# Kernel optimization log

Hardware: AMD Instinct MI355X
Metric: run time of the kernel (lower is better)

## Reference

```python
"""Hybrid autoregressive decoder trunk: DEPTH post-norm (DeepNorm) layers.

Each layer (a = ALPHA = (2*DEPTH)^(1/4)):
  x <- LN(a*x + 0.5*SwiGLU_1(x))                              macaron half-step FFN
  x <- LN(a*x + W_out [RG-LRU | GLA | ConformerConv](x W_in))  parallel head groups
  x <- LN(a*x + CrossAttn(x, mem))                            4-head memory read
  x <- LN(a*x + 0.5*SwiGLU_2(x))                              macaron half-step FFN
All token mixers are causal over positions.
Inputs: x (BATCH, SEQ, D_MODEL), mem (BATCH, MEM_LEN, D_MODEL), per-layer weights
stacked on a leading DEPTH axis. Output: (BATCH, SEQ, D_MODEL).
"""
import jax, jax.numpy as jnp
from jax import lax

D_MODEL = 1024
BATCH = 8
SEQ = 2048
DEPTH = 4

MEM_LEN = 256
D_FF = ((8 * D_MODEL // 3 + 255) // 256) * 256
D_MIX = D_MODEL
W_A = 3 * D_MIX // 8
W_B = 3 * D_MIX // 8
W_C = D_MIX - W_A - W_B
RG_BLOCK = 64
RG_HEADS = W_A // RG_BLOCK
RG_CONV_K = 4
RG_C = 8.0
GLA_HEADS = 4
GLA_DV = W_B // GLA_HEADS
GLA_DK = GLA_DV // 2
GLA_RANK = 16
GLA_TAU = 16.0
GLA_CHUNK = 64
CONV_K = 31
CONV_GROUPS = 4
XA_HEADS = 4
XA_HEAD_DIM = D_MODEL // XA_HEADS
ALPHA = (2.0 * DEPTH) ** 0.25
BETA = (8.0 * DEPTH) ** -0.25
EPS = 1e-5
SPLIT_SIZES = (W_A, W_A, GLA_HEADS * GLA_DK, GLA_HEADS * GLA_DK, W_B, W_B, GLA_RANK, 2 * W_C)
N_IN_COLS = 2 * W_A + 2 * GLA_HEADS * GLA_DK + 2 * W_B + GLA_RANK + 2 * W_C


def layer_norm(x, g, b):
    xf = x.astype(jnp.float32)
    mu = jnp.mean(xf, axis=-1, keepdims=True)
    var = jnp.mean(jnp.square(xf - mu), axis=-1, keepdims=True)
    y = (xf - mu) * lax.rsqrt(var + EPS)
    return (y * g + b).astype(x.dtype)


def swiglu(x, w_in, w_out):
    gate, up = jnp.split(x @ w_in, 2, axis=-1)
    return (jax.nn.silu(gate) * up) @ w_out


def causal_dwconv(x, w, b):
    k, c = w.shape
    y = lax.conv_general_dilated(x, w[:, None, :].astype(x.dtype), window_strides=(1,),
                                 padding=[(k - 1, 0)],
                                 dimension_numbers=("NWC", "WIO", "NWC"),
                                 feature_group_count=c)
    return y + b


def split_cols(h):
    idx = []
    acc = 0
    for s in SPLIT_SIZES[:-1]:
        acc += s
        idx.append(acc)
    return jnp.split(h, idx, axis=-1)


def _lin_combine(left, right):
    a1, b1 = left
    a2, b2 = right
    return a1 * a2, a2 * b1 + b2


def rglru_group(xa, ya, conv_w, conv_b, w_r, b_r, w_i, b_i, lam):
    bsz, s, w = xa.shape
    xc = causal_dwconv(xa, conv_w, conv_b)
    xh = xc.reshape(bsz, s, RG_HEADS, RG_BLOCK)
    r = jax.nn.sigmoid(jnp.einsum("bshi,hij->bshj", xh, w_r).reshape(bsz, s, w) + b_r)
    i = jax.nn.sigmoid(jnp.einsum("bshi,hij->bshj", xh, w_i).reshape(bsz, s, w) + b_i)
    log_a = -RG_C * r.astype(jnp.float32) * jax.nn.softplus(-lam.astype(jnp.float32))
    a = jnp.exp(log_a)
    u = jnp.sqrt(-jnp.expm1(2.0 * log_a)) * (i * xc).astype(jnp.float32)
    _, h = lax.associative_scan(_lin_combine, (a, u), axis=1)
    return (h * jax.nn.gelu(ya.astype(jnp.float32))).astype(xa.dtype)


def gla_chunked(q, k, v, log_alpha):
    bsz, s, h, dk = q.shape
    dv = v.shape[-1]
    n = s // GLA_CHUNK
    q = (q * (dk ** -0.5)).reshape(bsz, n, GLA_CHUNK, h, dk)
    k = k.reshape(bsz, n, GLA_CHUNK, h, dk)
    v = v.reshape(bsz, n, GLA_CHUNK, h, dv)
    bcum = jnp.cumsum(log_alpha.reshape(bsz, n, GLA_CHUNK, h, dk), axis=2)
    b_last = bcum[:, :, -1:]
    q_dec = q * jnp.exp(bcum)
    k_inv = k * jnp.exp(-bcum)
    scores = jnp.einsum("bnihd,bnjhd->bnhij", q_dec, k_inv)
    causal = jnp.tril(jnp.ones((GLA_CHUNK, GLA_CHUNK), dtype=bool))
    scores = jnp.where(causal, scores, 0.0)
    o_intra = jnp.einsum("bnhij,bnjhe->bnihe", scores, v)
    k_tail = k * jnp.exp(b_last - bcum)
    u = jnp.einsum("bnchd,bnche->bnhde", k_tail, v)
    decay = jnp.exp(b_last[:, :, 0])

    def step(state, inp):
        dec, inc = inp
        return dec[..., None] * state + inc, state

    init = jnp.zeros((bsz, h, dk, dv), jnp.float32)
    _, s_prev = lax.scan(step, init, (jnp.moveaxis(decay, 1, 0), jnp.moveaxis(u, 1, 0)))
    s_prev = jnp.moveaxis(s_prev, 0, 1)
    o_inter = jnp.einsum("bnihd,bnhde->bnihe", q_dec, s_prev)
    return (o_intra + o_inter).reshape(bsz, s, h, dv)


def gla_group(q, k, v, g, lr, w_gate, b_gate, norm_g):
    bsz, s, _ = q.shape
    f32 = jnp.float32
    gate_pre = (lr @ w_gate + b_gate).astype(f32)
    log_alpha = (jax.nn.log_sigmoid(gate_pre) / GLA_TAU).reshape(bsz, s, GLA_HEADS, GLA_DK)
    o = gla_chunked(q.astype(f32).reshape(bsz, s, GLA_HEADS, GLA_DK),
                    k.astype(f32).reshape(bsz, s, GLA_HEADS, GLA_DK),
                    v.astype(f32).reshape(bsz, s, GLA_HEADS, GLA_DV), log_alpha)
    o = o * lax.rsqrt(jnp.mean(jnp.square(o), axis=-1, keepdims=True) + EPS) * norm_g
    o = o.reshape(bsz, s, W_B) * jax.nn.silu(g.astype(f32))
    return o.astype(q.dtype)


def conformer_conv_group(c, dw_w, dw_b, gn_g, gn_b):
    bsz, s, _ = c.shape
    a, gate = jnp.split(c, 2, axis=-1)
    u = causal_dwconv(a * jax.nn.sigmoid(gate), dw_w, dw_b)
    uf = u.astype(jnp.float32).reshape(bsz, s, CONV_GROUPS, W_C // CONV_GROUPS)
    mu = jnp.mean(uf, axis=-1, keepdims=True)
    var = jnp.mean(jnp.square(uf - mu), axis=-1, keepdims=True)
    un = ((uf - mu) * lax.rsqrt(var + EPS)).reshape(bsz, s, W_C) * gn_g + gn_b
    return jax.nn.silu(un).astype(c.dtype)


def hybrid_mixer(x, w_in, rg_conv_w, rg_conv_b, rg_w_r, rg_b_r, rg_w_i, rg_b_i, rg_lambda,
                 gla_w_gate, gla_b_gate, gla_norm_g, cv_dw_w, cv_dw_b, cv_gn_g, cv_gn_b, w_out):
    xa, ya, q, k, v, g, lr, c = split_cols(x @ w_in)
    out_a = rglru_group(xa, ya, rg_conv_w, rg_conv_b, rg_w_r, rg_b_r, rg_w_i, rg_b_i, rg_lambda)
    out_b = gla_group(q, k, v, g, lr, gla_w_gate, gla_b_gate, gla_norm_g)
    out_c = conformer_conv_group(c, cv_dw_w, cv_dw_b, cv_gn_g, cv_gn_b)
    return jnp.concatenate([out_a, out_b, out_c], axis=-1) @ w_out


def memory_cross_attn(x, mem, w_q, w_kv, w_o):
    bsz, s, _ = x.shape
    m = mem.shape[1]
    q = (x @ w_q).reshape(bsz, s, XA_HEADS, XA_HEAD_DIM)
    k, v = jnp.split(mem @ w_kv, 2, axis=-1)
    k = k.reshape(bsz, m, XA_HEADS, XA_HEAD_DIM)
    v = v.reshape(bsz, m, XA_HEADS, XA_HEAD_DIM)
    scores = jnp.einsum("bshd,bmhd->bhsm", q, k).astype(jnp.float32) * (XA_HEAD_DIM ** -0.5)
    p = jax.nn.softmax(scores, axis=-1).astype(x.dtype)
    o = jnp.einsum("bhsm,bmhd->bshd", p, v).reshape(bsz, s, D_MODEL)
    return o @ w_o


def setup_inputs(seed: int = 0) -> dict:
    key = jax.random.key(seed)
    ks = iter(jax.random.split(key, 64))

    def nrm(shape, scale):
        return jax.random.normal(next(ks), shape, jnp.float32) * scale

    def gain(shape):
        return 1.0 + nrm(shape, 0.02)

    L = DEPTH
    u = jax.random.uniform(next(ks), (L, W_A), jnp.float32, minval=0.9, maxval=0.999)
    s_a = u ** (1.0 / RG_C)
    rg_lambda = jnp.log(s_a) - jnp.log1p(-s_a)
    xa_w_kv = jnp.concatenate([nrm((L, D_MODEL, D_MODEL), D_MODEL ** -0.5),
                               nrm((L, D_MODEL, D_MODEL), BETA * D_MODEL ** -0.5)], axis=-1)
    return {
        "x": nrm((BATCH, SEQ, D_MODEL), 1.0),
        "mem": nrm((BATCH, MEM_LEN, D_MODEL), 1.0),
        "ffn1_w_in": nrm((L, D_MODEL, 2 * D_FF), D_MODEL ** -0.5),
        "ffn1_w_out": nrm((L, D_FF, D_MODEL), BETA * D_FF ** -0.5),
        "ln1_g": gain((L, D_MODEL)),
        "ln1_b": nrm((L, D_MODEL), 0.02),
        "mix_w_in": nrm((L, D_MODEL, N_IN_COLS), D_MODEL ** -0.5),
        "rg_conv_w": nrm((L, RG_CONV_K, W_A), RG_CONV_K ** -0.5),
        "rg_conv_b": nrm((L, W_A), 0.01),
        "rg_w_r": nrm((L, RG_HEADS, RG_BLOCK, RG_BLOCK), RG_BLOCK ** -0.5),
        "rg_b_r": nrm((L, W_A), 0.01),
        "rg_w_i": nrm((L, RG_HEADS, RG_BLOCK, RG_BLOCK), RG_BLOCK ** -0.5),
        "rg_b_i": nrm((L, W_A), 0.01),
        "rg_lambda": rg_lambda,
        "gla_w_gate": nrm((L, GLA_RANK, GLA_HEADS * GLA_DK), GLA_RANK ** -0.5),
        "gla_b_gate": nrm((L, GLA_HEADS * GLA_DK), 0.01),
        "gla_norm_g": gain((L, GLA_DV)),
        "cv_dw_w": nrm((L, CONV_K, W_C), CONV_K ** -0.5),
        "cv_dw_b": nrm((L, W_C), 0.01),
        "cv_gn_g": gain((L, W_C)),
        "cv_gn_b": nrm((L, W_C), 0.02),
        "mix_w_out": nrm((L, D_MIX, D_MODEL), BETA * D_MIX ** -0.5),
        "ln2_g": gain((L, D_MODEL)),
        "ln2_b": nrm((L, D_MODEL), 0.02),
        "xa_w_q": nrm((L, D_MODEL, D_MODEL), D_MODEL ** -0.5),
        "xa_w_kv": xa_w_kv,
        "xa_w_o": nrm((L, D_MODEL, D_MODEL), BETA * D_MODEL ** -0.5),
        "ln3_g": gain((L, D_MODEL)),
        "ln3_b": nrm((L, D_MODEL), 0.02),
        "ffn2_w_in": nrm((L, D_MODEL, 2 * D_FF), D_MODEL ** -0.5),
        "ffn2_w_out": nrm((L, D_FF, D_MODEL), BETA * D_FF ** -0.5),
        "ln4_g": gain((L, D_MODEL)),
        "ln4_b": nrm((L, D_MODEL), 0.02),
    }


def reference(x, mem, ffn1_w_in, ffn1_w_out, ln1_g, ln1_b, mix_w_in, rg_conv_w, rg_conv_b,
              rg_w_r, rg_b_r, rg_w_i, rg_b_i, rg_lambda, gla_w_gate, gla_b_gate, gla_norm_g,
              cv_dw_w, cv_dw_b, cv_gn_g, cv_gn_b, mix_w_out, ln2_g, ln2_b, xa_w_q, xa_w_kv,
              xa_w_o, ln3_g, ln3_b, ffn2_w_in, ffn2_w_out, ln4_g, ln4_b):
    for l in range(DEPTH):
        x = layer_norm(ALPHA * x + 0.5 * swiglu(x, ffn1_w_in[l], ffn1_w_out[l]), ln1_g[l], ln1_b[l])
        mix = hybrid_mixer(x, mix_w_in[l], rg_conv_w[l], rg_conv_b[l], rg_w_r[l], rg_b_r[l],
                           rg_w_i[l], rg_b_i[l], rg_lambda[l], gla_w_gate[l], gla_b_gate[l],
                           gla_norm_g[l], cv_dw_w[l], cv_dw_b[l], cv_gn_g[l], cv_gn_b[l],
                           mix_w_out[l])
        x = layer_norm(ALPHA * x + mix, ln2_g[l], ln2_b[l])
        x = layer_norm(ALPHA * x + memory_cross_attn(x, mem, xa_w_q[l], xa_w_kv[l], xa_w_o[l]),
                       ln3_g[l], ln3_b[l])
        x = layer_norm(ALPHA * x + 0.5 * swiglu(x, ffn2_w_in[l], ffn2_w_out[l]), ln4_g[l], ln4_b[l])
    return x
```

## Files before the change

### kernel.hip

```cpp
#include <hip/hip_runtime.h>
#include <hip/hip_cooperative_groups.h>
#include <cstdio>
#include <cstdint>
namespace cg = cooperative_groups;

#define LAS __attribute__((address_space(3)))
typedef unsigned short bf16_t;
typedef short bf16x8 __attribute__((ext_vector_type(8)));
typedef float f32x4 __attribute__((ext_vector_type(4)));
typedef unsigned u32x4 __attribute__((ext_vector_type(4)));
typedef unsigned u32x2 __attribute__((ext_vector_type(2)));

constexpr int NB = 8, SEQ = 2048, MTOK = NB * SEQ, D = 1024, FF = 2816, NIN = 2448, NINP = 2560, DEPTH = 4, MEML = 256, MMEM = NB * MEML;
constexpr int WA = 384, WCV = 256;
constexpr float ALPHA = 1.6817928305074290f;
constexpr float EPS = 1e-5f;
constexpr int C_XA = 0, C_YA = 384, C_Q = 768, C_K = 960, C_V = 1152, C_G = 1536, C_LR = 1920, C_CA = 1936, C_CG = 2192;
constexpr int NTHREADS = 512;
constexpr int LDS_BYTES = 144 * 1024;

constexpr size_t al256(size_t x) { return (x + 255) & ~(size_t)255; }
constexpr size_t WS_W1T_A = 0;
constexpr size_t WS_W2T_A = WS_W1T_A + al256((size_t)2 * FF * D * 2);
constexpr size_t WS_W1T_B = WS_W2T_A + al256((size_t)D * FF * 2);
constexpr size_t WS_W2T_B = WS_W1T_B + al256((size_t)2 * FF * D * 2);
constexpr size_t WS_WINT = WS_W2T_B + al256((size_t)D * FF * 2);
constexpr size_t WS_WOUTT = WS_WINT + al256((size_t)NINP * D * 2);
constexpr size_t WS_WQT = WS_WOUTT + al256((size_t)D * D * 2);
constexpr size_t WS_WOT = WS_WQT + al256((size_t)D * D * 2);
constexpr size_t WS_WKVT = WS_WOT + al256((size_t)D * D * 2);
constexpr size_t WS_XN = WS_WKVT + al256((size_t)2 * D * D * 2);
constexpr size_t WS_Y = WS_XN + al256((size_t)MTOK * D * 2);
constexpr size_t WS_R1 = WS_Y + al256((size_t)MTOK * D * 4);
constexpr size_t WS_CAT = WS_R1 + al256((size_t)MTOK * FF * 2);
constexpr size_t WS_MEMB = WS_CAT + al256((size_t)MTOK * D * 2);
constexpr size_t WS_KM = WS_MEMB + al256((size_t)MMEM * D * 2);
constexpr size_t WS_VT = WS_KM + al256((size_t)MMEM * D * 2);
constexpr size_t WS_STATS = WS_VT + al256((size_t)MMEM * D * 2);
constexpr size_t WS_PSUM = WS_STATS + al256((size_t)MTOK * 2 * 4);
constexpr size_t WS_HLOC = WS_PSUM + al256((size_t)NB * 4 * SEQ * 4 * 4);
constexpr size_t WS_ACUM = WS_HLOC + al256((size_t)MTOK * WA * 4);
constexpr size_t WS_AEND = WS_ACUM + al256((size_t)MTOK * WA * 4);
constexpr size_t WS_HEND = WS_AEND + al256((size_t)NB * 32 * WA * 4);
constexpr size_t WS_CIN = WS_HEND + al256((size_t)NB * 32 * WA * 4);
constexpr size_t WS_U = WS_CIN + al256((size_t)NB * 32 * WA * 4);
constexpr size_t WS_DEC = WS_U + al256((size_t)NB * 32 * 4 * 4608 * 4);
constexpr size_t WS_BAR = WS_DEC + al256((size_t)NB * 32 * 4 * 48 * 4);
constexpr size_t WS_END = WS_BAR + al256((size_t)3456 * 4);
constexpr size_t R1_P_OFF = (size_t)MTOK * D * 2;

__device__ __forceinline__ float bf2f(bf16_t v) { return __uint_as_float(((unsigned)v) << 16); }
__device__ __forceinline__ unsigned f2bf(float f) { unsigned u = __float_as_uint(f); return (u + 0x7fffu + ((u >> 16) & 1u)) >> 16; }
__device__ __forceinline__ unsigned pk2(float lo, float hi) { return f2bf(lo) | (f2bf(hi) << 16); }
__device__ __forceinline__ float sigmoidf_(float x) { return 1.0f / (1.0f + __expf(-x)); }
__device__ __forceinline__ float siluf_(float x) { return x / (1.0f + __expf(-x)); }
__device__ __forceinline__ float gelu_tanh(float x) { const float u = 0.7978845608028654f * (x + 0.044715f * x * x * x); return 0.5f * x * (1.0f + tanhf(u)); }
__device__ __forceinline__ float wave_sum(float v) {
#pragma unroll
    for (int o = 1; o < 64; o <<= 1) v += __shfl_xor(v, o);
    return v;
}
#define LDS_WAIT() asm volatile("s_waitcnt lgkmcnt(0)" ::: "memory")
__device__ __forceinline__ int otid() { int t = threadIdx.x; asm volatile("" : "+v"(t)); return t; }


#define XB_TMO      128
#define XB_XCNT(j)  (256  + 64 * (j))
#define XB_XSUB(j)  (1280 + 64 * (j))
#define XB_XGEN(j)  (2304 + 64 * (j))
#define XB_TOP      3328
#define XB_TOPGEN   3392
#define XCD_BAR_WORDS 3456
#define XB_SPIN_CAP (1u << 18)
__device__ __forceinline__ unsigned xb_ld(unsigned* p)              { return __hip_atomic_load(p, __ATOMIC_RELAXED, __HIP_MEMORY_SCOPE_AGENT); }
__device__ __forceinline__ unsigned xb_add(unsigned* p, unsigned v) { return __hip_atomic_fetch_add(p, v, __ATOMIC_RELAXED, __HIP_MEMORY_SCOPE_AGENT); }
__device__ __forceinline__ unsigned xb_xcc_id() { return (unsigned)__builtin_amdgcn_s_getreg((3 << 11) | 20) & 0xFu; }
#define XB_SPIN(cond, bar) do { unsigned _sp = 0; while (cond) { __builtin_amdgcn_s_sleep(1); \
    if ((++_sp & 255u) == 0u) { if (xb_ld(&(bar)[XB_TMO])) break; if (_sp > XB_SPIN_CAP) { atomicAdd(&(bar)[XB_TMO], 1u); break; } } } } while (0)
struct XcdBarrier { unsigned* bar; unsigned x; volatile LAS unsigned* st; };
__device__ __forceinline__ XcdBarrier xcd_barrier_post(unsigned* bar, volatile LAS unsigned* st) {
    XcdBarrier b; b.bar = bar; b.x = xb_xcc_id(); b.st = st;
    if (threadIdx.x == 0) (void)xb_add(&bar[XB_XCNT(b.x)], 1u);
    return b;
}
__device__ __forceinline__ void xcd_barrier_complete(unsigned* bar, unsigned x, unsigned& nloc, unsigned& nx) {
    const unsigned G = gridDim.x * gridDim.y * gridDim.z;
    unsigned sum, cnt, mine, sp = 0u;
    for (;;) {
        sum = 0u; cnt = 0u; mine = 0u;
#pragma unroll
        for (unsigned j = 0; j < 16; ++j) { const unsigned c = xb_ld(&bar[XB_XCNT(j)]); sum += c; cnt += (c > 0u) ? 1u : 0u; mine = (j == x) ? c : mine; }
        if (sum == G) break;
        __builtin_amdgcn_s_sleep(1);
        if ((++sp & 255u) == 0u) { if (xb_ld(&bar[XB_TMO])) break; if (sp > XB_SPIN_CAP) { atomicAdd(&bar[XB_TMO], 1u); break; } }
    }
    nloc = mine > 0u ? mine : 1u; nx = cnt > 0u ? cnt : 1u;
}
__device__ __forceinline__ void xcd_barrier(const XcdBarrier& b) {
    asm volatile("s_waitcnt vmcnt(0)" ::: "memory");
    __syncthreads();
    if (threadIdx.x == 0) {
        unsigned* bar = b.bar;
        __builtin_amdgcn_s_waitcnt(0);
        unsigned nloc = b.st[0], nx = b.st[1];
        if (nloc == 0u) { xcd_barrier_complete(bar, b.x, nloc, nx); b.st[0] = nloc; b.st[1] = nx; }
        const unsigned old = xb_add(&bar[XB_XSUB(b.x)], 1u);
        const unsigned gen = old / nloc;
        if (old + 1u == (gen + 1u) * nloc) {
            __builtin_amdgcn_fence(__ATOMIC_RELEASE, "agent");
            asm volatile("s_waitcnt vmcnt(0)" ::: "memory");
            const unsigned og = xb_add(&bar[XB_TOP], 1u);
            const unsigned tg = og / nx;
            if (og + 1u == (tg + 1u) * nx) xb_add(&bar[XB_TOPGEN], 1u);
            else XB_SPIN(xb_ld(&bar[XB_TOPGEN]) == tg, bar);
            __builtin_amdgcn_fence(__ATOMIC_ACQUIRE, "agent");
            xb_add(&bar[XB_XGEN(b.x)], 1u);
            asm volatile("s_waitcnt vmcnt(0)" ::: "memory");
        } else {
            XB_SPIN(xb_ld(&bar[XB_XGEN(b.x)]) == gen, bar);
            __builtin_amdgcn_fence(__ATOMIC_ACQUIRE, "agent");
            asm volatile("s_waitcnt vmcnt(0)" ::: "memory");
        }
    }
    __syncthreads();
}

constexpr int BM = 256, BK = 64, HALF = 128, HTB = HALF * BK * 2, NXCD = 8, WGM = 8;
__device__ __forceinline__ int lds_byte(int r, int c) { const int st = (r >> 4) * 2 + (c >> 5), rr = r & 15, cc = c & 31, ob = rr * 64 + cc * 2; return st * 1024 + (ob ^ (((ob >> 9) & 1) << 5)); }
__device__ __forceinline__ void stage_rc(int b, int& R, int& C) { const int st = b / 1024, sb = b % 1024, swz = sb ^ (((sb >> 9) & 1) << 5); R = (st >> 1) * 16 + swz / 64; C = (st & 1) * 32 + (swz % 64) / 2; }
__device__ __forceinline__ int perm32(int rho) { const int n = rho >> 4, i = rho & 15; return 8 * (i >> 2) + 4 * n + (i & 3); }

struct Unit { int pm, pn; };

struct StdProb {
    const bf16_t* A; const bf16_t* Bt; int lda, ldb, K;
    int nM, nN, nwg, G, c;
    __device__ __forceinline__ void init(const bf16_t* A_, const bf16_t* Bt_, int lda_, int ldb_, int K_, int M_, int N_, int G_, int c_) {
        A = A_; Bt = Bt_; lda = lda_; ldb = ldb_; K = K_; nM = M_ / BM; nN = N_ / BM; nwg = nM * nN; G = G_; c = c_; }
    __device__ __forceinline__ bool next(int i, Unit& u) const {
        const long L = (long)i * G + c; if (L >= nwg) return false;
        int wgid = (int)L; { const int q = nwg / NXCD, r = nwg % NXCD, xcd = wgid % NXCD, off = wgid / NXCD; wgid = (xcd < r ? xcd * (q + 1) : r * (q + 1) + (xcd - r) * q) + off; }
        const int nig = WGM * nN, gid = wgid / nig, fm = gid * WGM, gsz = (nM - fm) < WGM ? (nM - fm) : WGM;
        u.pm = fm + ((wgid % nig) % gsz); u.pn = (wgid % nig) / gsz; return true;
    }
    __device__ __forceinline__ const char* aptr(const Unit& u) const { return (const char*)(A + (size_t)u.pm * BM * lda); }
    __device__ __forceinline__ const char* bptr(const Unit& u) const { return (const char*)(Bt + (size_t)u.pn * BM * ldb); }
};
struct ScoreProb {
    const bf16_t* Q; const bf16_t* Km; int lda, ldb, K; int G, c;
    __device__ __forceinline__ bool next(int i, Unit& u) const { const long L = (long)i * G + c; if (L >= 256) return false; u.pm = (int)L; u.pn = 0; return true; }
    __device__ __forceinline__ const char* aptr(const Unit& u) const { const int b = u.pm >> 5, h = (u.pm >> 3) & 3, mt = u.pm & 7; return (const char*)(Q + ((size_t)(b * SEQ + mt * 256) * D + h * 256)); }
    __device__ __forceinline__ const char* bptr(const Unit& u) const { const int b = u.pm >> 5, h = (u.pm >> 3) & 3; return (const char*)(Km + ((size_t)(b * MEML) * D + h * 256)); }
};
struct PVProb {
    const bf16_t* P; const bf16_t* VT; int lda, ldb, K; int G, c;
    __device__ __forceinline__ bool next(int i, Unit& u) const { const long L = (long)i * G + c; if (L >= 256) return false; u.pm = (int)L; u.pn = 0; return true; }
    __device__ __forceinline__ const char* aptr(const Unit& u) const { return (const char*)(P + (size_t)u.pm * 256 * 256); }
    __device__ __forceinline__ const char* bptr(const Unit& u) const { const int b = u.pm >> 5, h = (u.pm >> 3) & 3; return (const char*)(VT + ((size_t)(h * 256) * MMEM + b * MEML)); }
};

struct EpiSwiGLU {
    static constexpr bool PERM = true;
    bf16_t* H;
    __device__ __forceinline__ void operator()(const f32x4 (&acc)[2][2][4][2], const Unit& u, int wr, int wc, int fr, int fq) const {
        const int row0 = u.pm * BM + wr * 64 + fr, col0 = u.pn * 128 + wc * 32 + 8 * fq;
#pragma unroll
        for (int ai = 0; ai < 2; ++ai)
#pragma unroll
            for (int m = 0; m < 4; ++m) {
                bf16_t* rowp = H + (size_t)(row0 + ai * HALF + m * 16) * FF + col0;
                const f32x4 g0 = acc[ai][0][m][0], g1 = acc[ai][0][m][1], u0 = acc[ai][1][m][0], u1 = acc[ai][1][m][1];
                u32x4 w;
                w.x = pk2(siluf_(g0[0]) * u0[0], siluf_(g0[1]) * u0[1]); w.y = pk2(siluf_(g0[2]) * u0[2], siluf_(g0[3]) * u0[3]);
                w.z = pk2(siluf_(g1[0]) * u1[0], siluf_(g1[1]) * u1[1]); w.w = pk2(siluf_(g1[2]) * u1[2], siluf_(g1[3]) * u1[3]);
                *(u32x4*)rowp = w;
            }
    }
};
struct EpiBf16 {
    static constexpr bool PERM = true;
    bf16_t* O; int ldc; float scale;
    __device__ __forceinline__ void operator()(const f32x4 (&acc)[2][2][4][2], const Unit& u, int wr, int wc, int fr, int fq) const {
        const int row0 = u.pm * BM + wr * 64 + fr, col0 = u.pn * BM + wc * 32 + 8 * fq;
#pragma unroll
        for (int ai = 0; ai < 2; ++ai)
#pragma unroll
            for (int m = 0; m < 4; ++m) {
                bf16_t* rowp = O + (size_t)(row0 + ai * HALF + m * 16) * ldc + col0;
#pragma unroll
                for (int bj = 0; bj < 2; ++bj) {
                    const f32x4 v0 = acc[ai][bj][m][0] * scale, v1 = acc[ai][bj][m][1] * scale;
                    u32x4 w; w.x = pk2(v0[0], v0[1]); w.y = pk2(v0[2], v0[3]); w.z = pk2(v1[0], v1[1]); w.w = pk2(v1[2], v1[3]);
                    *(u32x4*)(rowp + bj * HALF) = w;
                }
            }
    }
};
struct EpiRes {
    static constexpr bool PERM = false;
    float* Y; const float* Xin; const float* stats; const float* g; const float* b; float scale;
    __device__ __forceinline__ void operator()(const f32x4 (&acc)[2][2][4][2], const Unit& u, int wr, int wc, int fr, int fq) const {
        const int row0 = u.pm * BM + wr * 64 + fr, col0 = u.pn * BM + wc * 32 + 4 * fq;
        f32x4 gv[2][2], bv[2][2];
#pragma unroll
        for (int bj = 0; bj < 2; ++bj)
#pragma unroll
            for (int n = 0; n < 2; ++n) { gv[bj][n] = *(const f32x4*)(g + col0 + bj * HALF + n * 16); bv[bj][n] = *(const f32x4*)(b + col0 + bj * HALF + n * 16); }
#pragma unroll
        for (int ai = 0; ai < 2; ++ai)
#pragma unroll
            for (int m = 0; m < 4; ++m) {
                const int row = row0 + ai * HALF + m * 16;
                const float mean = stats[2 * row], rstd = stats[2 * row + 1];
                float* rowp = Y + (size_t)row * D + col0;
                const float* xrow = Xin ? (Xin + (size_t)row * D + col0) : rowp;
#pragma unroll
                for (int bj = 0; bj < 2; ++bj)
#pragma unroll
                    for (int n = 0; n < 2; ++n) {
                        f32x4 xv = *(const f32x4*)(xrow + bj * HALF + n * 16);
                        if (!Xin) xv = (xv - mean) * rstd * gv[bj][n] + bv[bj][n];
                        *(f32x4*)(rowp + bj * HALF + n * 16) = xv * ALPHA + acc[ai][bj][m][n] * scale;
                    }
            }
    }
};
struct EpiExp {
    static constexpr bool PERM = true;
    bf16_t* P; float* psum;
    __device__ __forceinline__ void operator()(const f32x4 (&acc)[2][2][4][2], const Unit& u, int wr, int wc, int fr, int fq) const {
        const int row0 = u.pm * BM + wr * 64 + fr, col0 = wc * 32 + 8 * fq;
#pragma unroll
        for (int ai = 0; ai < 2; ++ai)
#pragma unroll
            for (int m = 0; m < 4; ++m) {
                const int row = row0 + ai * HALF + m * 16;
                bf16_t* rowp = P + (size_t)row * 256 + col0;
                float s = 0.f;
#pragma unroll
                for (int bj = 0; bj < 2; ++bj) {
                    unsigned e[8];
#pragma unroll
                    for (int j = 0; j < 4; ++j) { e[j] = f2bf(__expf(fminf(acc[ai][bj][m][0][j], 80.f))); e[4 + j] = f2bf(__expf(fminf(acc[ai][bj][m][1][j], 80.f))); }
#pragma unroll
                    for (int j = 0; j < 8; ++j) s += __uint_as_float(e[j] << 16);
                    u32x4 w; w.x = e[0] | (e[1] << 16); w.y = e[2] | (e[3] << 16); w.z = e[4] | (e[5] << 16); w.w = e[6] | (e[7] << 16);
                    *(u32x4*)(rowp + bj * HALF) = w;
                }
                s += __shfl_xor(s, 16); s += __shfl_xor(s, 32);
                if (fq == 0) psum[(size_t)row * 4 + wc] = s;
            }
    }
};
struct EpiPV {
    static constexpr bool PERM = true;
    bf16_t* O; const float* psum;
    __device__ __forceinline__ void operator()(const f32x4 (&acc)[2][2][4][2], const Unit& u, int wr, int wc, int fr, int fq) const {
        const int b = u.pm >> 5, h = (u.pm >> 3) & 3, mt = u.pm & 7;
        const int rl0 = wr * 64 + fr, col0 = h * 256 + wc * 32 + 8 * fq;
#pragma unroll
        for (int ai = 0; ai < 2; ++ai)
#pragma unroll
            for (int m = 0; m < 4; ++m) {
                int rl = rl0 + ai * HALF + m * 16; asm volatile("" : "+v"(rl));
                const f32x4 ps = *(const f32x4*)(psum + ((size_t)u.pm * 256 + rl) * 4);
                const float inv = 1.0f / ((ps[0] + ps[1]) + (ps[2] + ps[3]));
                bf16_t* rowp = O + (size_t)(b * SEQ + mt * 256 + rl) * D + col0;
#pragma unroll
                for (int bj = 0; bj < 2; ++bj) {
                    const f32x4 v0 = acc[ai][bj][m][0] * inv, v1 = acc[ai][bj][m][1] * inv;
                    u32x4 w; w.x = pk2(v0[0], v0[1]); w.y = pk2(v0[2], v0[3]); w.z = pk2(v1[0], v1[1]); w.w = pk2(v1[2], v1[3]);
                    *(u32x4*)(rowp + bj * HALF) = w;
                }
                __builtin_amdgcn_sched_barrier(0);
            }
    }
};

template <class Prob, class Epi>
__device__ __forceinline__ void gemm_phase(LAS unsigned char* lds, const Prob& S, const Epi& E) {
    const int tid = otid(), wid = __builtin_amdgcn_readfirstlane(tid >> 6), lane = tid & 63, wr = wid >> 2, wc = wid & 3, fr = lane & 15, fq = lane >> 4;
    const int K = S.K, nt = K / BK, lda = S.lda, ldb = S.ldb;
    unsigned voffA[2], voffB[2];
#pragma unroll
    for (int i = 0; i < 2; ++i) { int R, C; stage_rc(tid * 16 + i * 8192, R, C); const int Rb = Epi::PERM ? ((R & ~31) + perm32(R & 31)) : R;
        voffA[i] = (unsigned)(R * lda + C) * 2u; voffB[i] = (unsigned)(Rb * ldb + C) * 2u; }
    const size_t kstep = (size_t)(BK * 2);
    const size_t hA = (size_t)HALF * lda * 2, hB = (size_t)HALF * ldb * 2;
    const unsigned ldsw = (unsigned)wid * 1024u;
    const int aoff = lds_byte(wr * 64 + fr, fq * 8), boff = lds_byte(wc * 32 + fr, fq * 8);
#define PG8_SA(b, h) (((b) * 2 + (h)) * HTB)
#define PG8_SB(b, h) ((4 + (b) * 2 + (h)) * HTB)
#define PG8_STAGE(bufoff, gbase, voff) do { _Pragma("unroll") for (int _i = 0; _i < 2; ++_i) \
        __builtin_amdgcn_global_load_lds((const unsigned*)((const char*)(gbase) + (voff)[_i]), (LAS unsigned*)(lds + (bufoff) + ldsw + _i * 8192), 16, 0, 0); } while (0)
#define PG8_LDA(dst, b, h) do { _Pragma("unroll") for (int m = 0; m < 4; ++m) _Pragma("unroll") for (int k = 0; k < 2; ++k) dst[m][k] = *(const LAS bf16x8*)(lds + PG8_SA(b, h) + aoff + m * 2048 + k * 1024); } while (0)
#define PG8_LDB(dst, b, h) do { _Pragma("unroll") for (int n = 0; n < 2; ++n) _Pragma("unroll") for (int k = 0; k < 2; ++k) dst[n][k] = *(const LAS bf16x8*)(lds + PG8_SB(b, h) + boff + n * 2048 + k * 1024); } while (0)
#define PG8_MMA(ai, bj, At, Bt) do { __builtin_amdgcn_s_setprio(1); _Pragma("unroll") for (int m = 0; m < 4; ++m) _Pragma("unroll") for (int n = 0; n < 2; ++n) _Pragma("unroll") for (int k = 0; k < 2; ++k) \
        acc[ai][bj][m][n] = __builtin_amdgcn_mfma_f32_16x16x32_bf16(Bt[n][k], At[m][k], acc[ai][bj][m][n], 0, 0, 0); __builtin_amdgcn_s_setprio(0); } while (0)
#define PG8_WAIT_V(n) asm volatile("s_waitcnt vmcnt(" #n ")" ::: "memory")
#define PG8_WAIT_L(n) asm volatile("s_waitcnt lgkmcnt(" #n ")" ::: "memory")
#define PG8_BAR __builtin_amdgcn_s_barrier()
#define PG8_SCHED __builtin_amdgcn_sched_barrier(0)
    Unit cur, nxt; int ui = 0;
    if (!S.next(0, cur)) return;
    f32x4 acc[2][2][4][2];
#pragma unroll
    for (int a = 0; a < 2; ++a)
#pragma unroll
        for (int b = 0; b < 2; ++b)
#pragma unroll
            for (int m = 0; m < 4; ++m)
#pragma unroll
                for (int n = 0; n < 2; ++n) acc[a][b][m][n] = (f32x4){0.f, 0.f, 0.f, 0.f};
    bf16x8 At[4][2], B0[2][2], B1[2][2];
    const char* cA = S.aptr(cur); const char* cB = S.bptr(cur);
    PG8_STAGE(PG8_SB(0, 0), cB, voffB); PG8_STAGE(PG8_SA(0, 0), cA, voffA); PG8_STAGE(PG8_SB(0, 1), cB + hB, voffB); PG8_STAGE(PG8_SA(0, 1), cA + hA, voffA);
    if (wr == 1) PG8_BAR;
    PG8_WAIT_V(4); PG8_BAR;
    PG8_STAGE(PG8_SB(1, 0), cB + kstep, voffB); PG8_STAGE(PG8_SA(1, 0), cA + kstep, voffA); PG8_STAGE(PG8_SB(1, 1), cB + hB + kstep, voffB);
    PG8_WAIT_V(6); PG8_BAR;
    for (;;) {
        const bool has_next = S.next(ui + 1, nxt);
        const char* nA = has_next ? S.aptr(nxt) : cA; const char* nB = has_next ? S.bptr(nxt) : cB;
        for (int t = 0; t < nt; t += 2) {
            const bool last = (t == nt - 2);
            const char* a1 = cA + (size_t)(t + 1) * kstep;
            const char* a2 = last ? nA : cA + (size_t)(t + 2) * kstep; const char* b2 = last ? nB : cB + (size_t)(t + 2) * kstep;
            const char* a3 = a2 + kstep; const char* b3 = b2 + kstep;
            PG8_LDB(B0, 0, 0); PG8_SCHED; PG8_LDA(At, 0, 0); PG8_STAGE(PG8_SA(1, 1), a1 + hA, voffA);
            PG8_WAIT_L(8); PG8_BAR; PG8_WAIT_L(0); PG8_MMA(0, 0, At, B0); PG8_BAR; PG8_SCHED;
            PG8_LDB(B1, 0, 1); PG8_STAGE(PG8_SB(0, 0), b2, voffB);
            PG8_BAR; PG8_WAIT_L(0); PG8_MMA(0, 1, At, B1); PG8_BAR;
            PG8_LDA(At, 0, 1); PG8_STAGE(PG8_SA(0, 0), a2, voffA);
            PG8_BAR; PG8_WAIT_L(0); PG8_MMA(1, 0, At, B0); PG8_BAR; PG8_SCHED;
            PG8_STAGE(PG8_SB(0, 1), b2 + hB, voffB);
            PG8_WAIT_V(6); PG8_BAR; PG8_MMA(1, 1, At, B1); PG8_BAR;
            PG8_LDB(B0, 1, 0); PG8_SCHED; PG8_LDA(At, 1, 0); PG8_STAGE(PG8_SA(0, 1), a2 + hA, voffA);
            PG8_WAIT_L(8); PG8_BAR; PG8_WAIT_L(0); PG8_MMA(0, 0, At, B0); PG8_BAR; PG8_SCHED;
            PG8_LDB(B1, 1, 1); PG8_STAGE(PG8_SB(1, 0), b3, voffB);
            PG8_BAR; PG8_WAIT_L(0); PG8_MMA(0, 1, At, B1); PG8_BAR;
            PG8_LDA(At, 1, 1); PG8_STAGE(PG8_SA(1, 0), a3, voffA);
            PG8_BAR; PG8_WAIT_L(0); PG8_MMA(1, 0, At, B0); PG8_BAR; PG8_SCHED;
            PG8_STAGE(PG8_SB(1, 1), b3 + hB, voffB);
            PG8_WAIT_V(6); PG8_BAR; PG8_MMA(1, 1, At, B1); PG8_BAR;
        }
        E(acc, cur, wr, wc, fr, fq);
        if (!has_next) break;
#pragma unroll
        for (int a = 0; a < 2; ++a)
#pragma unroll
            for (int b = 0; b < 2; ++b)
#pragma unroll
                for (int m = 0; m < 4; ++m)
#pragma unroll
                    for (int n = 0; n < 2; ++n) acc[a][b][m][n] = (f32x4){0.f, 0.f, 0.f, 0.f};
        cur = nxt; cA = nA; cB = nB; ++ui;
    }
    PG8_WAIT_V(0);
    if (wr == 0) PG8_BAR;
    PG8_BAR;
#undef PG8_SA
#undef PG8_SB
#undef PG8_STAGE
#undef PG8_LDA
#undef PG8_LDB
#undef PG8_MMA
#undef PG8_WAIT_V
#undef PG8_WAIT_L
#undef PG8_BAR
#undef PG8_SCHED
}

struct Args { const float* in[33]; float* out; unsigned char* ws; int ph_lo, ph_hi; };
typedef const Args __attribute__((address_space(4))) KArgs;
enum { I_X = 0, I_MEM, I_F1IN, I_F1OUT, I_LN1G, I_LN1B, I_MIXIN, I_RGCW, I_RGCB, I_RGWR, I_RGBR, I_RGWI, I_RGBI, I_RGLAM, I_GLAWG, I_GLABG, I_GLANG,
       I_CVW, I_CVB, I_CVGG, I_CVGB, I_MIXOUT, I_LN2G, I_LN2B, I_XAQ, I_XAKV, I_XAO, I_LN3G, I_LN3B, I_F2IN, I_F2OUT, I_LN4G, I_LN4B };

__device__ __forceinline__ void transpose_item(const float* W, int K, int Nsrc, int k0, int n0, bf16_t* WT, int drow0, LAS float* scr, int lane) {
    const int col = n0 + (lane & 31); const bool ok = col < Nsrc;
#pragma unroll 8
    for (int i = 0; i < 32; ++i) { const int kk = 2 * i + (lane >> 5); scr[kk * 33 + (lane & 31)] = ok ? W[(size_t)(k0 + kk) * Nsrc + col] : 0.f; }
    LDS_WAIT();
    const int c = lane & 7;
#pragma unroll
    for (int j = 0; j < 4; ++j) { const int n = (lane >> 3) + 8 * j; const LAS float* s = scr + (8 * c) * 33 + n;
        u32x4 o; o.x = pk2(s[0 * 33], s[1 * 33]); o.y = pk2(s[2 * 33], s[3 * 33]); o.z = pk2(s[4 * 33], s[5 * 33]); o.w = pk2(s[6 * 33], s[7 * 33]);
        *(u32x4*)(WT + (size_t)(drow0 + n) * K + k0 + 8 * c) = o; }
    LDS_WAIT();
}
__device__ __forceinline__ int w1_row(int n0) { const int up = n0 >= FF ? 1 : 0, j = n0 - up * FF; return 256 * (j >> 7) + 128 * up + (j & 127); }

__device__ __forceinline__ void convert_weights(KArgs& a, int l, LAS unsigned char* lds) {
    const int tid_ = otid(); const int lane = tid_ & 63, wave = tid_ >> 6;
    LAS float* scr = (LAS float*)(lds + wave * 16384);
    const int gw = blockIdx.x * 8 + wave, NGW = gridDim.x * 8;
    unsigned char* ws = a.ws;
    constexpr int I_1 = (D / 64) * (2 * FF / 32), I_2 = (FF / 64) * (D / 32), I_IN = (D / 64) * (NINP / 32), I_SQ = (D / 64) * (D / 32), I_KV = (D / 64) * (2 * D / 32);
    constexpr int NITEMS = 2 * I_1 + 2 * I_2 + I_IN + 3 * I_SQ + I_KV;
    for (int it = gw; it < NITEMS; it += NGW) {
        int r = it;
        if (r < I_1) { const int nb = 2 * FF / 32, kb = r / nb, n0 = (r % nb) * 32; transpose_item(a.in[I_F1IN] + (size_t)l * D * 2 * FF, D, 2 * FF, kb * 64, n0, (bf16_t*)(ws + WS_W1T_A), w1_row(n0), scr, lane); continue; } r -= I_1;
        if (r < I_1) { const int nb = 2 * FF / 32, kb = r / nb, n0 = (r % nb) * 32; transpose_item(a.in[I_F2IN] + (size_t)l * D * 2 * FF, D, 2 * FF, kb * 64, n0, (bf16_t*)(ws + WS_W1T_B), w1_row(n0), scr, lane); continue; } r -= I_1;
        if (r < I_2) { const int nb = D / 32, kb = r / nb, n0 = (r % nb) * 32; transpose_item(a.in[I_F1OUT] + (size_t)l * FF * D, FF, D, kb * 64, n0, (bf16_t*)(ws + WS_W2T_A), n0, scr, lane); continue; } r -= I_2;
        if (r < I_2) { const int nb = D / 32, kb = r / nb, n0 = (r % nb) * 32; transpose_item(a.in[I_F2OUT] + (size_t)l * FF * D, FF, D, kb * 64, n0, (bf16_t*)(ws + WS_W2T_B), n0, scr, lane); continue; } r -= I_2;
        if (r < I_IN) { const int nb = NINP / 32, kb = r / nb, n0 = (r % nb) * 32; transpose_item(a.in[I_MIXIN] + (size_t)l * D * NIN, D, NIN, kb * 64, n0, (bf16_t*)(ws + WS_WINT), n0, scr, lane); continue; } r -= I_IN;
        if (r < I_SQ) { const int nb = D / 32, kb = r / nb, n0 = (r % nb) * 32; transpose_item(a.in[I_MIXOUT] + (size_t)l * D * D, D, D, kb * 64, n0, (bf16_t*)(ws + WS_WOUTT), n0, scr, lane); continue; } r -= I_SQ;
        if (r < I_SQ) { const int nb = D / 32, kb = r / nb, n0 = (r % nb) * 32; transpose_item(a.in[I_XAQ] + (size_t)l * D * D, D, D, kb * 64, n0, (bf16_t*)(ws + WS_WQT), n0, scr, lane); continue; } r -= I_SQ;
        if (r < I_SQ) { const int nb = D / 32, kb = r / nb, n0 = (r % nb) * 32; transpose_item(a.in[I_XAO] + (size_t)l * D * D, D, D, kb * 64, n0, (bf16_t*)(ws + WS_WOT), n0, scr, lane); continue; } r -= I_SQ;
        { const int nb = 2 * D / 32, kb = r / nb, n0 = (r % nb) * 32; transpose_item(a.in[I_XAKV] + (size_t)l * D * 2 * D, D, 2 * D, kb * 64, n0, (bf16_t*)(ws + WS_WKVT), n0, scr, lane); }
    }
}
__device__ __forceinline__ void cvt_rows(const float* src, bf16_t* dst, size_t n) {
    const size_t g = (size_t)blockIdx.x * NTHREADS + otid(), NT = (size_t)gridDim.x * NTHREADS;
    for (size_t i = g; i < n / 4; i += NT) { const f32x4 v = ((const f32x4*)src)[i]; u32x2 o; o.x = pk2(v[0], v[1]); o.y = pk2(v[2], v[3]); ((u32x2*)dst)[i] = o; }
}
__device__ __forceinline__ void ln_phase(const float* Y, const float* g, const float* b, bf16_t* XN, float* stats, float* out) {
    const int tid_ = otid(); const int lane = tid_ & 63, wave = tid_ >> 6;
    const int gw = blockIdx.x * 8 + wave, NGW = gridDim.x * 8;
    f32x4 gv[4], bv[4];
#pragma unroll
    for (int j = 0; j < 4; ++j) { gv[j] = ((const f32x4*)g)[64 * j + lane]; bv[j] = ((const f32x4*)b)[64 * j + lane]; }
    for (int row = gw; row < MTOK; row += NGW) {
        const f32x4* xr = (const f32x4*)(Y + (size_t)row * D) + lane;
        f32x4 v[4]; float s = 0.f;
#pragma unroll
        for (int j = 0; j < 4; ++j) { v[j] = xr[64 * j]; s += (v[j][0] + v[j][1]) + (v[j][2] + v[j][3]); }
        const float mean = wave_sum(s) * (1.f / D); float s2 = 0.f;
#pragma unroll
        for (int j = 0; j < 4; ++j) { const f32x4 d = v[j] - mean; s2 += (d[0] * d[0] + d[1] * d[1]) + (d[2] * d[2] + d[3] * d[3]); }
        const float rstd = 1.0f / sqrtf(wave_sum(s2) * (1.f / D) + EPS);
        if (lane == 0) { stats[2 * row] = mean; stats[2 * row + 1] = rstd; }
        u32x2* o8 = (u32x2*)(XN + (size_t)row * D) + lane;
#pragma unroll
        for (int j = 0; j < 4; ++j) {
            const f32x4 o = (v[j] - mean) * rstd * gv[j] + bv[j];
            u32x2 w; w.x = pk2(o[0], o[1]); w.y = pk2(o[2], o[3]); o8[64 * j] = w;
            if (out) ((f32x4*)(out + (size_t)row * D))[64 * j + lane] = o;
        }
    }
}

__device__ __forceinline__ void rg_local(KArgs& a, int l, int item, LAS float* L) {
    const int tid = otid();
    const int hd = item % 6, bn = item / 6, b = bn >> 5, n = bn & 31, t0 = n * 64, tokbase = b * SEQ;
    const bf16_t* PROJ = (const bf16_t*)(a.ws + WS_R1);
    LAS float* xa_s = L; LAS float* xc_s = L + 4288; LAS float* wr_s = L + 8448; LAS float* wi_s = L + 12544; LAS float* a_s = L + 16640; LAS float* u_s = L + 20736;
    for (int e = tid; e < 67 * 64; e += NTHREADS) { const int r = e >> 6, c = e & 63, s = t0 - 3 + r;
        xa_s[e] = s >= 0 ? bf2f(PROJ[(size_t)(tokbase + s) * NINP + C_XA + hd * 64 + c]) : 0.f; }
    { const float* wr = a.in[I_RGWR] + (size_t)(l * 6 + hd) * 4096; const float* wi = a.in[I_RGWI] + (size_t)(l * 6 + hd) * 4096;
      for (int e = tid; e < 4096; e += NTHREADS) { wr_s[e] = wr[e]; wi_s[e] = wi[e]; } }
    __syncthreads();
    { const float* cw = a.in[I_RGCW] + (size_t)l * 4 * WA; const float* cb = a.in[I_RGCB] + (size_t)l * WA;
      for (int e = tid; e < 4096; e += NTHREADS) { const int t = e >> 6, c = e & 63, ch = hd * 64 + c; float acc = cb[ch];
#pragma unroll
          for (int k = 0; k < 4; ++k) acc += cw[k * WA + ch] * xa_s[(t + k) * 64 + c];
          xc_s[t * 65 + c] = acc; } }
    __syncthreads();
    { const int t = tid >> 3, jg = tid & 7;
      float racc[8], iacc[8];
#pragma unroll
      for (int j = 0; j < 8; ++j) { racc[j] = 0.f; iacc[j] = 0.f; }
      for (int i = 0; i < 64; ++i) {
          const float x = xc_s[t * 65 + i];
          const f32x4 r0 = *(const LAS f32x4*)(wr_s + i * 64 + jg * 8), r1 = *(const LAS f32x4*)(wr_s + i * 64 + jg * 8 + 4);
          const f32x4 i0 = *(const LAS f32x4*)(wi_s + i * 64 + jg * 8), i1 = *(const LAS f32x4*)(wi_s + i * 64 + jg * 8 + 4);
#pragma unroll
          for (int j = 0; j < 4; ++j) { racc[j] += x * r0[j]; racc[4 + j] += x * r1[j]; iacc[j] += x * i0[j]; iacc[4 + j] += x * i1[j]; }
      }
      const float* br = a.in[I_RGBR] + (size_t)l * WA + hd * 64; const float* bi = a.in[I_RGBI] + (size_t)l * WA + hd * 64; const float* lam = a.in[I_RGLAM] + (size_t)l * WA + hd * 64;
#pragma unroll
      for (int jj = 0; jj < 8; ++jj) { const int j = jg * 8 + jj;
          const float r = sigmoidf_(racc[jj] + br[j]), ig = sigmoidf_(iacc[jj] + bi[j]);
          const float z = -lam[j]; const float sp = fmaxf(z, 0.f) + log1pf(__expf(-fabsf(z)));
          const float log_a = -8.0f * r * sp; const float av = __expf(log_a);
          const float uv = sqrtf(-expm1f(2.0f * log_a)) * (ig * xc_s[t * 65 + j]);
          a_s[t * 64 + j] = av; u_s[t * 64 + j] = uv; }
    }
    __syncthreads();
    if (tid < 64) { const int c = tid; float H = 0.f, P = 1.f;
        float* HLOC = (float*)(a.ws + WS_HLOC); float* ACUM = (float*)(a.ws + WS_ACUM);
        for (int t = 0; t < 64; ++t) { const float av = a_s[t * 64 + c]; H = av * H + u_s[t * 64 + c]; P *= av;
            const size_t idx = (size_t)(tokbase + t0 + t) * WA + hd * 64 + c; HLOC[idx] = H; ACUM[idx] = P; }
        ((float*)(a.ws + WS_AEND))[(size_t)bn * WA + hd * 64 + c] = P; ((float*)(a.ws + WS_HEND))[(size_t)bn * WA + hd * 64 + c] = H; }
    __syncthreads();
}
__device__ __forceinline__ void gla_bcum(KArgs& a, int l, int tok0, int h, LAS float* lr_s, LAS float* wg_s, LAS float* bg_s, LAS float* bc_s) {
    const int tid = otid();
    const bf16_t* PROJ = (const bf16_t*)(a.ws + WS_R1);
    for (int e = tid; e < 1024; e += NTHREADS) { const int t = e >> 4, r = e & 15; lr_s[e] = bf2f(PROJ[(size_t)(tok0 + t) * NINP + C_LR + r]); }
    for (int e = tid; e < 768; e += NTHREADS) { const int r = e / 48, d = e % 48; wg_s[e] = a.in[I_GLAWG][(size_t)(l * 16 + r) * 192 + h * 48 + d]; }
    if (tid < 48) bg_s[tid] = a.in[I_GLABG][(size_t)l * 192 + h * 48 + tid];
    __syncthreads();
    for (int e = tid; e < 3072; e += NTHREADS) { const int t = e / 48, d = e % 48; float acc = bg_s[d];
#pragma unroll
        for (int r = 0; r < 16; ++r) acc += lr_s[t * 16 + r] * wg_s[r * 48 + d];
        const float ls = fminf(acc, 0.f) - log1pf(__expf(-fabsf(acc)));
        bc_s[e] = ls * (1.0f / 16.0f); }
    __syncthreads();
    if (tid < 48) { float s = 0.f; for (int t = 0; t < 64; ++t) { s += bc_s[t * 48 + tid]; bc_s[t * 48 + tid] = s; } }
    __syncthreads();
}
__device__ __forceinline__ void gla1(KArgs& a, int l, int item, LAS float* L) {
    const int tid = otid();
    const int h = item & 3, bn = item >> 2, b = bn >> 5, n = bn & 31, tok0 = b * SEQ + n * 64;
    const bf16_t* PROJ = (const bf16_t*)(a.ws + WS_R1);
    LAS float* lr_s = L; LAS float* wg_s = L + 1024; LAS float* bg_s = L + 1792; LAS float* bc_s = L + 1856; LAS float* k_s = L + 4928; LAS float* v_s = L + 8000;
    for (int e = tid; e < 3072; e += NTHREADS) { const int t = e / 48, d = e % 48; k_s[e] = bf2f(PROJ[(size_t)(tok0 + t) * NINP + C_K + h * 48 + d]); }
    for (int e = tid; e < 6144; e += NTHREADS) { const int t = e / 96, c = e % 96; v_s[e] = bf2f(PROJ[(size_t)(tok0 + t) * NINP + C_V + h * 96 + c]); }
    gla_bcum(a, l, tok0, h, lr_s, wg_s, bg_s, bc_s);
    for (int e = tid; e < 3072; e += NTHREADS) { const int d = e % 48; k_s[e] *= __expf(bc_s[63 * 48 + d] - bc_s[e]); }
    __syncthreads();
    { const int dg = tid >> 5, eg = tid & 31; float acc[3][3];
#pragma unroll
      for (int x = 0; x < 3; ++x)
#pragma unroll
          for (int y = 0; y < 3; ++y) acc[x][y] = 0.f;
      for (int t = 0; t < 64; ++t) { float kv[3], vv[3];
#pragma unroll
          for (int x = 0; x < 3; ++x) { kv[x] = k_s[t * 48 + dg + 16 * x]; vv[x] = v_s[t * 96 + eg + 32 * x]; }
#pragma unroll
          for (int x = 0; x < 3; ++x)
#pragma unroll
              for (int y = 0; y < 3; ++y) acc[x][y] += kv[x] * vv[y]; }
      float* U = (float*)(a.ws + WS_U) + (size_t)(bn * 4 + h) * 4608;
#pragma unroll
      for (int x = 0; x < 3; ++x)
#pragma unroll
          for (int y = 0; y < 3; ++y) U[(dg + 16 * x) * 96 + eg + 32 * y] = acc[x][y];
      if (tid < 48) ((float*)(a.ws + WS_DEC))[(size_t)(bn * 4 + h) * 48 + tid] = __expf(bc_s[63 * 48 + tid]);
    }
    __syncthreads();
}
__device__ __forceinline__ void conv_item(KArgs& a, int l, int item, LAS float* L) {
    const int tid = otid();
    const int b = item >> 6, ck = item & 63, t0 = ck * 32, tokbase = b * SEQ;
    const bf16_t* PROJ = (const bf16_t*)(a.ws + WS_R1);
    bf16_t* CAT = (bf16_t*)(a.ws + WS_CAT);
    for (int e = tid; e < 62 * 256; e += NTHREADS) { const int r = e >> 8, c = e & 255, s = t0 - 30 + r; float v = 0.f;
        if (s >= 0) { const bf16_t* p = PROJ + (size_t)(tokbase + s) * NINP; v = bf2f(p[C_CA + c]) * sigmoidf_(bf2f(p[C_CG + c])); }
        L[e] = v; }
    __syncthreads();
    { const int c = tid & 255, half = tid >> 8;
      float w[31];
#pragma unroll
      for (int k = 0; k < 31; ++k) w[k] = a.in[I_CVW][(size_t)(l * 31 + k) * WCV + c];
      const float bias = a.in[I_CVB][(size_t)l * WCV + c], gg = a.in[I_CVGG][(size_t)l * WCV + c], gb = a.in[I_CVGB][(size_t)l * WCV + c];
      for (int tt = 0; tt < 16; ++tt) { const int t = half * 16 + tt; float u = bias;
#pragma unroll
          for (int k = 0; k < 31; ++k) u += w[k] * L[(t + k) * 256 + c];
          const float mean = wave_sum(u) * (1.f / 64.f); const float dv = u - mean; const float var = wave_sum(dv * dv) * (1.f / 64.f);
          const float un = dv * (1.0f / sqrtf(var + EPS)) * gg + gb;
          CAT[(size_t)(tokbase + t0 + t) * D + 768 + c] = (bf16_t)f2bf(siluf_(un)); }
    }
    __syncthreads();
}
__device__ __forceinline__ void mixer2(KArgs& a) {
    const int g = blockIdx.x * NTHREADS + otid(), NT = gridDim.x * NTHREADS;
    { const float* AEND = (const float*)(a.ws + WS_AEND); const float* HEND = (const float*)(a.ws + WS_HEND); float* CIN = (float*)(a.ws + WS_CIN);
      for (int idx = g; idx < NB * WA; idx += NT) { const int b = idx / WA, c = idx % WA; float ae[32], he[32];
#pragma unroll
          for (int n = 0; n < 32; ++n) { ae[n] = AEND[(size_t)(b * 32 + n) * WA + c]; he[n] = HEND[(size_t)(b * 32 + n) * WA + c]; }
          float H = 0.f;
#pragma unroll
          for (int n = 0; n < 32; ++n) { CIN[(size_t)(b * 32 + n) * WA + c] = H; H = ae[n] * H + he[n]; } } }
    { float* U = (float*)(a.ws + WS_U); const float* DEC = (const float*)(a.ws + WS_DEC);
      for (int idx = g; idx < 32 * 4608; idx += NT) { const int bh = idx / 4608, de = idx % 4608, d = de / 96, b = bh >> 2, h = bh & 3; float uv[32], dc[32];
#pragma unroll
          for (int n = 0; n < 32; ++n) { uv[n] = U[(size_t)((b * 32 + n) * 4 + h) * 4608 + de]; dc[n] = DEC[(size_t)((b * 32 + n) * 4 + h) * 48 + d]; }
          float S = 0.f;
#pragma unroll
          for (int n = 0; n < 32; ++n) { U[(size_t)((b * 32 + n) * 4 + h) * 4608 + de] = S; S = dc[n] * S + uv[n]; } } }
}
__device__ __forceinline__ void rg_final(KArgs& a) {
    const int g = blockIdx.x * NTHREADS + otid(), NT = gridDim.x * NTHREADS;
    const float* HLOC = (const float*)(a.ws + WS_HLOC); const float* ACUM = (const float*)(a.ws + WS_ACUM); const float* CIN = (const float*)(a.ws + WS_CIN);
    const bf16_t* PROJ = (const bf16_t*)(a.ws + WS_R1); bf16_t* CAT = (bf16_t*)(a.ws + WS_CAT);
    for (int e = g; e < MTOK * WA; e += NT) { const int t = e / WA, c = e % WA;
        const float h = HLOC[e] + ACUM[e] * CIN[(size_t)(t >> 6) * WA + c];
        const float ya = bf2f(PROJ[(size_t)t * NINP + C_YA + c]);
        CAT[(size_t)t * D + c] = (bf16_t)f2bf(h * gelu_tanh(ya)); }
}
__device__ __forceinline__ void gla3(KArgs& a, int l, int item, LAS float* L) {
    const int tid = otid();
    const int h = item & 3, bn = item >> 2, b = bn >> 5, n = bn & 31, tok0 = b * SEQ + n * 64;
    const bf16_t* PROJ = (const bf16_t*)(a.ws + WS_R1); bf16_t* CAT = (bf16_t*)(a.ws + WS_CAT);
    LAS float* lr_s = L; LAS float* wg_s = L + 1024; LAS float* bg_s = L + 1792; LAS float* bc_s = L + 1856; LAS float* q_s = L + 4928; LAS float* k_s = L + 8256;
    LAS float* v_s = L + 11584; LAS float* sp_s = L + 17728; LAS float* sc_s = L + 22336;
    for (int e = tid; e < 3072; e += NTHREADS) { const int t = e / 48, d = e % 48; const bf16_t* p = PROJ + (size_t)(tok0 + t) * NINP + h * 48 + d;
        q_s[t * 52 + d] = bf2f(p[C_Q]); k_s[t * 52 + d] = bf2f(p[C_K]); }
    for (int e = tid; e < 6144; e += NTHREADS) { const int t = e / 96, c = e % 96; v_s[e] = bf2f(PROJ[(size_t)(tok0 + t) * NINP + C_V + h * 96 + c]); }
    { const float* U = (const float*)(a.ws + WS_U) + (size_t)(bn * 4 + h) * 4608; for (int e = tid; e < 4608; e += NTHREADS) sp_s[e] = U[e]; }
    gla_bcum(a, l, tok0, h, lr_s, wg_s, bg_s, bc_s);
    for (int e = tid; e < 3072; e += NTHREADS) { const int t = e / 48, d = e % 48; const float bc = bc_s[e];
        q_s[t * 52 + d] *= 0.14433756729740643f * __expf(bc); k_s[t * 52 + d] *= __expf(-bc); }
    __syncthreads();
    { const int ig = tid >> 4, jg = tid & 15; float acc[2][4];
#pragma unroll
      for (int x = 0; x < 2; ++x)
#pragma unroll
          for (int y = 0; y < 4; ++y) acc[x][y] = 0.f;
#pragma unroll 4
      for (int d4 = 0; d4 < 12; ++d4) {
          f32x4 qv[2], kv[4];
#pragma unroll
          for (int x = 0; x < 2; ++x) qv[x] = *(const LAS f32x4*)(q_s + (ig + 32 * x) * 52 + 4 * d4);
#pragma unroll
          for (int y = 0; y < 4; ++y) kv[y] = *(const LAS f32x4*)(k_s + (jg + 16 * y) * 52 + 4 * d4);
#pragma unroll
          for (int x = 0; x < 2; ++x)
#pragma unroll
              for (int y = 0; y < 4; ++y) acc[x][y] += (qv[x][0] * kv[y][0] + qv[x][1] * kv[y][1]) + (qv[x][2] * kv[y][2] + qv[x][3] * kv[y][3]);
      }
#pragma unroll
      for (int x = 0; x < 2; ++x)
#pragma unroll
          for (int y = 0; y < 4; ++y) { const int i = ig + 32 * x, j = jg + 16 * y; sc_s[i * 68 + j] = (j <= i) ? acc[x][y] : 0.f; }
    }
    __syncthreads();
    { const int ig = tid >> 5, eg = tid & 31; float acc[4][3];
#pragma unroll
      for (int x = 0; x < 4; ++x)
#pragma unroll
          for (int y = 0; y < 3; ++y) acc[x][y] = 0.f;
      for (int j4 = 0; j4 < 16; ++j4) {
          f32x4 s4[4];
#pragma unroll
          for (int x = 0; x < 4; ++x) s4[x] = *(const LAS f32x4*)(sc_s + (ig + 16 * x) * 68 + 4 * j4);
#pragma unroll
          for (int jj = 0; jj < 4; ++jj) { float vv[3];
#pragma unroll
              for (int y = 0; y < 3; ++y) vv[y] = v_s[(4 * j4 + jj) * 96 + eg + 32 * y];
#pragma unroll
              for (int x = 0; x < 4; ++x)
#pragma unroll
                  for (int y = 0; y < 3; ++y) acc[x][y] += s4[x][jj] * vv[y]; }
      }
      for (int d4 = 0; d4 < 12; ++d4) {
          f32x4 q4[4];
#pragma unroll
          for (int x = 0; x < 4; ++x) q4[x] = *(const LAS f32x4*)(q_s + (ig + 16 * x) * 52 + 4 * d4);
#pragma unroll
          for (int dd = 0; dd < 4; ++dd) { float sv[3];
#pragma unroll
              for (int y = 0; y < 3; ++y) sv[y] = sp_s[(4 * d4 + dd) * 96 + eg + 32 * y];
#pragma unroll
              for (int x = 0; x < 4; ++x)
#pragma unroll
                  for (int y = 0; y < 3; ++y) acc[x][y] += q4[x][dd] * sv[y]; }
      }
      const float* ng = a.in[I_GLANG] + (size_t)l * 96;
#pragma unroll
      for (int x = 0; x < 4; ++x) { const int i = ig + 16 * x;
          float ss = acc[x][0] * acc[x][0] + acc[x][1] * acc[x][1] + acc[x][2] * acc[x][2];
#pragma unroll
          for (int o = 1; o < 32; o <<= 1) ss += __shfl_xor(ss, o);
          const float r = 1.0f / sqrtf(ss * (1.f / 96.f) + EPS);
#pragma unroll
          for (int y = 0; y < 3; ++y) { const int e = eg + 32 * y;
              const float gate = bf2f(PROJ[(size_t)(tok0 + i) * NINP + C_G + h * 96 + e]);
              CAT[(size_t)(tok0 + i) * D + WA + h * 96 + e] = (bf16_t)f2bf(acc[x][y] * r * ng[e] * siluf_(gate)); } }
    }
    __syncthreads();
}

constexpr int PH_PER_LAYER = 17, N_PHASES = 1 + DEPTH * PH_PER_LAYER;

__device__ __forceinline__ void run_phase(KArgs& a, int p, LAS unsigned char* lds) {
    unsigned char* ws = a.ws;
    const int G = gridDim.x, bx = blockIdx.x;
    bf16_t* XN = (bf16_t*)(ws + WS_XN); float* Y = (float*)(ws + WS_Y); float* STATS = (float*)(ws + WS_STATS);
    if (p == 0) {
        convert_weights(a, 0, lds);
        cvt_rows(a.in[I_X], XN, (size_t)MTOK * D);
        cvt_rows(a.in[I_MEM], (bf16_t*)(ws + WS_MEMB), (size_t)MMEM * D);
        return;
    }
    const int l = (p - 1) / PH_PER_LAYER, s = (p - 1) % PH_PER_LAYER;
#ifdef TEST_ONLY
    if (s != TEST_ONLY) return;
#endif
    switch (s) {
    case 0: case 14: {
        StdProb S; S.init(XN, (const bf16_t*)(ws + (s == 0 ? WS_W1T_A : WS_W1T_B)), D, D, D, MTOK, 2 * FF, G, bx);
        EpiSwiGLU E{(bf16_t*)(ws + WS_R1)};
        gemm_phase(lds, S, E);
    } break;
    case 1: case 7: case 12: case 15: {
        const bf16_t* A; const bf16_t* Bt; int K; const float* g; const float* b; float scale; const float* Xin = nullptr;
        if (s == 1) { A = (const bf16_t*)(ws + WS_R1); Bt = (const bf16_t*)(ws + WS_W2T_A); K = FF; scale = 0.5f;
            if (l == 0) { Xin = a.in[I_X]; g = a.in[I_LN4G]; b = a.in[I_LN4B]; } else { g = a.in[I_LN4G] + (size_t)(l - 1) * D; b = a.in[I_LN4B] + (size_t)(l - 1) * D; } }
        else if (s == 7) { A = (const bf16_t*)(ws + WS_CAT); Bt = (const bf16_t*)(ws + WS_WOUTT); K = D; scale = 1.0f; g = a.in[I_LN1G] + (size_t)l * D; b = a.in[I_LN1B] + (size_t)l * D; }
        else if (s == 12) { A = (const bf16_t*)(ws + WS_CAT); Bt = (const bf16_t*)(ws + WS_WOT); K = D; scale = 1.0f; g = a.in[I_LN2G] + (size_t)l * D; b = a.in[I_LN2B] + (size_t)l * D; }
        else { A = (const bf16_t*)(ws + WS_R1); Bt = (const bf16_t*)(ws + WS_W2T_B); K = FF; scale = 0.5f; g = a.in[I_LN3G] + (size_t)l * D; b = a.in[I_LN3B] + (size_t)l * D; }
        StdProb S; S.init(A, Bt, K, K, K, MTOK, D, G, bx);
        EpiRes E{Y, Xin, STATS, g, b, scale};
        gemm_phase(lds, S, E);
    } break;
    case 2: case 8: case 13: case 16: {
        const float* gp = s == 2 ? a.in[I_LN1G] : s == 8 ? a.in[I_LN2G] : s == 13 ? a.in[I_LN3G] : a.in[I_LN4G];
        const float* bp = s == 2 ? a.in[I_LN1B] : s == 8 ? a.in[I_LN2B] : s == 13 ? a.in[I_LN3B] : a.in[I_LN4B];
        const bool fin = (s == 16 && l == DEPTH - 1);
        ln_phase(Y, gp + (size_t)l * D, bp + (size_t)l * D, XN, STATS, fin ? a.out : nullptr);
        if (s == 16 && l + 1 < DEPTH) convert_weights(a, l + 1, lds);
    } break;
    case 3: {
        { StdProb S; S.init(XN, (const bf16_t*)(ws + WS_WINT), D, D, D, MTOK, NINP, G, bx);
          EpiBf16 E{(bf16_t*)(ws + WS_R1), NINP, 1.0f}; gemm_phase(lds, S, E); }
        { StdProb S; S.init((const bf16_t*)(ws + WS_MEMB), (const bf16_t*)(ws + WS_WKVT), D, D, D, MMEM, D, G, (bx + G - (G / 2)) % G);
          EpiBf16 E{(bf16_t*)(ws + WS_KM), D, 1.0f}; gemm_phase(lds, S, E); }
        { StdProb S; S.init((const bf16_t*)(ws + WS_WKVT) + (size_t)D * D, (const bf16_t*)(ws + WS_MEMB), D, D, D, D, MMEM, G, (bx + G - (G / 2 + 32)) % G);
          EpiBf16 E{(bf16_t*)(ws + WS_VT), MMEM, 1.0f}; gemm_phase(lds, S, E); }
    } break;
    case 4: {
        LAS float* L = (LAS float*)lds;
        for (int it = bx; it < 3072; it += G) { if (it < 1536) rg_local(a, l, it, L); else if (it < 2560) gla1(a, l, it - 1536, L); else conv_item(a, l, it - 2560, L); }
    } break;
    case 5: mixer2(a); break;
    case 6: {
        LAS float* L = (LAS float*)lds;
        rg_final(a);
        for (int it = bx; it < 1024; it += G) gla3(a, l, it, L);
    } break;
    case 9: {
        StdProb S; S.init(XN, (const bf16_t*)(ws + WS_WQT), D, D, D, MTOK, D, G, bx);
        EpiBf16 E{(bf16_t*)(ws + WS_R1), D, 0.0625f}; gemm_phase(lds, S, E);
    } break;
    case 10: {
        ScoreProb S{(const bf16_t*)(ws + WS_R1), (const bf16_t*)(ws + WS_KM), D, D, 256, G, bx};
        EpiExp E{(bf16_t*)(ws + WS_R1 + R1_P_OFF), (float*)(ws + WS_PSUM)}; gemm_phase(lds, S, E);
    } break;
    case 11: {
        PVProb S{(const bf16_t*)(ws + WS_R1 + R1_P_OFF), (const bf16_t*)(ws + WS_VT), 256, MMEM, 256, G, bx};
        EpiPV E{(bf16_t*)(ws + WS_CAT), (const float*)(ws + WS_PSUM)}; gemm_phase(lds, S, E);
    } break;
    default: break;
    }
}

__global__ void __launch_bounds__(NTHREADS, 2) fwd_megakernel(Args args) {
    extern __shared__ __attribute__((aligned(16))) unsigned char lds_raw[];
    LAS unsigned char* lds = (LAS unsigned char*)lds_raw;
    cg::grid_group grid = cg::this_grid();
    volatile LAS unsigned* st = (volatile LAS unsigned*)(lds + 131072 + 4096);
    if (threadIdx.x < 2) st[threadIdx.x] = 0u;
    unsigned* barw = (unsigned*)(args.ws + WS_BAR);
    if (blockIdx.x == 0) for (int i = threadIdx.x; i < XCD_BAR_WORDS; i += NTHREADS) barw[i] = 0u;
    __syncthreads();
    XcdBarrier xb; xb.bar = barw; xb.x = 0; xb.st = st;
    const int ph_lo = args.ph_lo, ph_hi = args.ph_hi;
    for (int p = ph_lo; p < ph_hi; ++p) {
        KArgs* ap = (KArgs*)__builtin_amdgcn_kernarg_segment_ptr();
        asm volatile("" : "+s"(ap));
        run_phase(*ap, p, lds);
        if (p + 1 < ph_hi) {
            if (p == ph_lo) { grid.sync(); xb = xcd_barrier_post(barw, st); }
            else xcd_barrier(xb);
        }
    }
}

extern "C" void kernel_launch(void* const* d_in, const int* in_sizes, int n_in, void* d_out, int out_size, void* d_ws, size_t ws_size, hipStream_t stream) {
    static int grid = 0;
    if (grid == 0) {
        if (n_in != 33 || ws_size < WS_END) { fprintf(stderr, "kernel_launch: unexpected n_in %d or ws_size %zu (need %zu)\n", n_in, ws_size, (size_t)WS_END); grid = -1; return; }
        int dev = 0, cus = 0, per_cu = 0;
        (void)hipGetDevice(&dev);
        (void)hipDeviceGetAttribute(&cus, hipDeviceAttributeMultiprocessorCount, dev);
        if (hipFuncSetAttribute((const void*)fwd_megakernel, hipFuncAttributeMaxDynamicSharedMemorySize, LDS_BYTES) != hipSuccess) { fprintf(stderr, "kernel_launch: hipFuncSetAttribute failed\n"); grid = -1; return; }
        if (hipOccupancyMaxActiveBlocksPerMultiprocessor(&per_cu, (const void*)fwd_megakernel, NTHREADS, LDS_BYTES) != hipSuccess || per_cu < 1) { fprintf(stderr, "kernel_launch: occupancy query says %d\n", per_cu); per_cu = 1; }
        (void)hipGetLastError();
        grid = cus > 0 ? cus : 256;
    }
    if (grid < 0) return;
    Args a{};
    for (int i = 0; i < 33; ++i) a.in[i] = (const float*)d_in[i];
    a.out = (float*)d_out; a.ws = (unsigned char*)d_ws; a.ph_lo = 0; a.ph_hi = N_PHASES;
    void* kargs[] = {&a};
    hipError_t e = hipLaunchCooperativeKernel((const void*)fwd_megakernel, dim3(grid), dim3(NTHREADS), kargs, LDS_BYTES, stream);
    if (e != hipSuccess) fprintf(stderr, "cooperative launch failed: %s (grid %d)\n", hipGetErrorString(e), grid);
}
```

Baseline: 5.961 ms.

## Vectorize small mixer phases, parallelize local scans, prefetch LN rows

Several changes to the small mixer phases. In the RG-LRU, GLA and conv phases, scalar bf16 loads into LDS become 128-bit vector loads that are unpacked in registers. The serial 64-step scans (RG-LRU local recurrence and GLA cumulative decay) become two-level segmented scans across more threads. The conv computes four outputs per pass so each LDS load is reused across them, and rg_final is vectorized. LayerNorm software-prefetches the next row, and a disabled probe macro for re-running phases is added. These target latency-bound, serialized small phases, at the cost of more register pressure and more complex code.

```diff
diff --git a/kernel.hip b/kernel.hip
--- a/kernel.hip
+++ b/kernel.hip
@@ -420,11 +420,18 @@
     f32x4 gv[4], bv[4];
 #pragma unroll
     for (int j = 0; j < 4; ++j) { gv[j] = ((const f32x4*)g)[64 * j + lane]; bv[j] = ((const f32x4*)b)[64 * j + lane]; }
+    f32x4 v[4];
+    if (gw < MTOK) { const f32x4* xr = (const f32x4*)(Y + (size_t)gw * D) + lane;
+#pragma unroll
+        for (int j = 0; j < 4; ++j) v[j] = xr[64 * j]; }
     for (int row = gw; row < MTOK; row += NGW) {
-        const f32x4* xr = (const f32x4*)(Y + (size_t)row * D) + lane;
-        f32x4 v[4]; float s = 0.f;
-#pragma unroll
-        for (int j = 0; j < 4; ++j) { v[j] = xr[64 * j]; s += (v[j][0] + v[j][1]) + (v[j][2] + v[j][3]); }
+        f32x4 nv[4]; const int nrow = row + NGW;
+        if (nrow < MTOK) { const f32x4* xr = (const f32x4*)(Y + (size_t)nrow * D) + lane;
+#pragma unroll
+            for (int j = 0; j < 4; ++j) nv[j] = xr[64 * j]; }
+        float s = 0.f;
+#pragma unroll
+        for (int j = 0; j < 4; ++j) s += (v[j][0] + v[j][1]) + (v[j][2] + v[j][3]);
         const float mean = wave_sum(s) * (1.f / D); float s2 = 0.f;
 #pragma unroll
         for (int j = 0; j < 4; ++j) { const f32x4 d = v[j] - mean; s2 += (d[0] * d[0] + d[1] * d[1]) + (d[2] * d[2] + d[3] * d[3]); }
@@ -437,29 +444,54 @@
             u32x2 w; w.x = pk2(o[0], o[1]); w.y = pk2(o[2], o[3]); o8[64 * j] = w;
             if (out) ((f32x4*)(out + (size_t)row * D))[64 * j + lane] = o;
         }
-    }
-}
+#pragma unroll
+        for (int j = 0; j < 4; ++j) v[j] = nv[j];
+    }
+}
+
+__device__ __forceinline__ void unpack8(const u32x4 w, f32x4& lo, f32x4& hi) {
+    lo[0] = __uint_as_float(w.x << 16); lo[1] = __uint_as_float(w.x & 0xffff0000u); lo[2] = __uint_as_float(w.y << 16); lo[3] = __uint_as_float(w.y & 0xffff0000u);
+    hi[0] = __uint_as_float(w.z << 16); hi[1] = __uint_as_float(w.z & 0xffff0000u); hi[2] = __uint_as_float(w.w << 16); hi[3] = __uint_as_float(w.w & 0xffff0000u);
+}
+__device__ __forceinline__ void st8(LAS float* p, const u32x4 w) { f32x4 lo, hi; unpack8(w, lo, hi); *(LAS f32x4*)p = lo; *(LAS f32x4*)(p + 4) = hi; }
 
 __device__ __forceinline__ void rg_local(KArgs& a, int l, int item, LAS float* L) {
     const int tid = otid();
     const int hd = item % 6, bn = item / 6, b = bn >> 5, n = bn & 31, t0 = n * 64, tokbase = b * SEQ;
     const bf16_t* PROJ = (const bf16_t*)(a.ws + WS_R1);
     LAS float* xa_s = L; LAS float* xc_s = L + 4288; LAS float* wr_s = L + 8448; LAS float* wi_s = L + 12544; LAS float* a_s = L + 16640; LAS float* u_s = L + 20736;
-    for (int e = tid; e < 67 * 64; e += NTHREADS) { const int r = e >> 6, c = e & 63, s = t0 - 3 + r;
-        xa_s[e] = s >= 0 ? bf2f(PROJ[(size_t)(tokbase + s) * NINP + C_XA + hd * 64 + c]) : 0.f; }
-    { const float* wr = a.in[I_RGWR] + (size_t)(l * 6 + hd) * 4096; const float* wi = a.in[I_RGWI] + (size_t)(l * 6 + hd) * 4096;
-      for (int e = tid; e < 4096; e += NTHREADS) { wr_s[e] = wr[e]; wi_s[e] = wi[e]; } }
-    __syncthreads();
-    { const float* cw = a.in[I_RGCW] + (size_t)l * 4 * WA; const float* cb = a.in[I_RGCB] + (size_t)l * WA;
-      for (int e = tid; e < 4096; e += NTHREADS) { const int t = e >> 6, c = e & 63, ch = hd * 64 + c; float acc = cb[ch];
-#pragma unroll
-          for (int k = 0; k < 4; ++k) acc += cw[k * WA + ch] * xa_s[(t + k) * 64 + c];
-          xc_s[t * 65 + c] = acc; } }
-    __syncthreads();
-    { const int t = tid >> 3, jg = tid & 7;
+    LAS float* sg_s = L + 24832;
+    const int c = tid & 63;
+    {
+        const u32x4 z = {0u, 0u, 0u, 0u}; u32x4 xv0 = z, xv1 = z;
+        { const int r = tid >> 3, s = t0 - 3 + r; if (s >= 0) xv0 = *(const u32x4*)(PROJ + (size_t)(tokbase + s) * NINP + C_XA + hd * 64 + (tid & 7) * 8); }
+        if (tid < 24) { const int r = 64 + (tid >> 3), s = t0 - 3 + r; xv1 = *(const u32x4*)(PROJ + (size_t)(tokbase + s) * NINP + C_XA + hd * 64 + (tid & 7) * 8); }
+        const f32x4* wr4 = (const f32x4*)(a.in[I_RGWR] + (size_t)(l * 6 + hd) * 4096); const f32x4* wi4 = (const f32x4*)(a.in[I_RGWI] + (size_t)(l * 6 + hd) * 4096);
+        const f32x4 w0 = wr4[tid], w1 = wr4[tid + 512], w2 = wi4[tid], w3 = wi4[tid + 512];
+        st8(xa_s + tid * 8, xv0); if (tid < 24) st8(xa_s + (512 + tid) * 8, xv1);
+        *(LAS f32x4*)(wr_s + tid * 4) = w0; *(LAS f32x4*)(wr_s + (tid + 512) * 4) = w1; *(LAS f32x4*)(wi_s + tid * 4) = w2; *(LAS f32x4*)(wi_s + (tid + 512) * 4) = w3;
+    }
+    const int ch = hd * 64 + c;
+    float cw[4];
+#pragma unroll
+    for (int k = 0; k < 4; ++k) cw[k] = a.in[I_RGCW][(size_t)(l * 4 + k) * WA + ch];
+    const float cbv = a.in[I_RGCB][(size_t)l * WA + ch];
+    const int jg = tid & 7;
+    const f32x4 br0 = *(const f32x4*)(a.in[I_RGBR] + (size_t)l * WA + hd * 64 + jg * 8), br1 = *(const f32x4*)(a.in[I_RGBR] + (size_t)l * WA + hd * 64 + jg * 8 + 4);
+    const f32x4 bi0 = *(const f32x4*)(a.in[I_RGBI] + (size_t)l * WA + hd * 64 + jg * 8), bi1 = *(const f32x4*)(a.in[I_RGBI] + (size_t)l * WA + hd * 64 + jg * 8 + 4);
+    const f32x4 lm0 = *(const f32x4*)(a.in[I_RGLAM] + (size_t)l * WA + hd * 64 + jg * 8), lm1 = *(const f32x4*)(a.in[I_RGLAM] + (size_t)l * WA + hd * 64 + jg * 8 + 4);
+    __syncthreads();
+#pragma unroll
+    for (int i = 0; i < 8; ++i) { const int t = (tid >> 6) + 8 * i; float acc = cbv;
+#pragma unroll
+        for (int k = 0; k < 4; ++k) acc += cw[k] * xa_s[(t + k) * 64 + c];
+        xc_s[t * 65 + c] = acc; }
+    __syncthreads();
+    { const int t = tid >> 3;
       float racc[8], iacc[8];
 #pragma unroll
       for (int j = 0; j < 8; ++j) { racc[j] = 0.f; iacc[j] = 0.f; }
+#pragma unroll 4
       for (int i = 0; i < 64; ++i) {
           const float x = xc_s[t * 65 + i];
           const f32x4 r0 = *(const LAS f32x4*)(wr_s + i * 64 + jg * 8), r1 = *(const LAS f32x4*)(wr_s + i * 64 + jg * 8 + 4);
@@ -467,61 +499,97 @@
 #pragma unroll
           for (int j = 0; j < 4; ++j) { racc[j] += x * r0[j]; racc[4 + j] += x * r1[j]; iacc[j] += x * i0[j]; iacc[4 + j] += x * i1[j]; }
       }
-      const float* br = a.in[I_RGBR] + (size_t)l * WA + hd * 64; const float* bi = a.in[I_RGBI] + (size_t)l * WA + hd * 64; const float* lam = a.in[I_RGLAM] + (size_t)l * WA + hd * 64;
 #pragma unroll
       for (int jj = 0; jj < 8; ++jj) { const int j = jg * 8 + jj;
-          const float r = sigmoidf_(racc[jj] + br[j]), ig = sigmoidf_(iacc[jj] + bi[j]);
-          const float z = -lam[j]; const float sp = fmaxf(z, 0.f) + log1pf(__expf(-fabsf(z)));
+          const float brv = jj < 4 ? br0[jj & 3] : br1[jj & 3], biv = jj < 4 ? bi0[jj & 3] : bi1[jj & 3], lmv = jj < 4 ? lm0[jj & 3] : lm1[jj & 3];
+          const float r = sigmoidf_(racc[jj] + brv), ig = sigmoidf_(iacc[jj] + biv);
+          const float z = -lmv; const float sp = fmaxf(z, 0.f) + log1pf(__expf(-fabsf(z)));
           const float log_a = -8.0f * r * sp; const float av = __expf(log_a);
           const float uv = sqrtf(-expm1f(2.0f * log_a)) * (ig * xc_s[t * 65 + j]);
           a_s[t * 64 + j] = av; u_s[t * 64 + j] = uv; }
     }
     __syncthreads();
-    if (tid < 64) { const int c = tid; float H = 0.f, P = 1.f;
+    {
+        const int seg = tid >> 6; float hl[8], pl[8]; float H = 0.f, P = 1.f;
+#pragma unroll
+        for (int k = 0; k < 8; ++k) { const float av = a_s[(seg * 8 + k) * 64 + c]; H = av * H + u_s[(seg * 8 + k) * 64 + c]; P *= av; hl[k] = H; pl[k] = P; }
+        sg_s[seg * 64 + c] = P; sg_s[512 + seg * 64 + c] = H;
+        __syncthreads();
+        float Hc = 0.f, Pc = 1.f;
+#pragma unroll
+        for (int s2 = 0; s2 < 7; ++s2) { const float ps = sg_s[s2 * 64 + c], hs = sg_s[512 + s2 * 64 + c]; if (s2 < seg) { Hc = ps * Hc + hs; Pc *= ps; } }
         float* HLOC = (float*)(a.ws + WS_HLOC); float* ACUM = (float*)(a.ws + WS_ACUM);
-        for (int t = 0; t < 64; ++t) { const float av = a_s[t * 64 + c]; H = av * H + u_s[t * 64 + c]; P *= av;
-            const size_t idx = (size_t)(tokbase + t0 + t) * WA + hd * 64 + c; HLOC[idx] = H; ACUM[idx] = P; }
-        ((float*)(a.ws + WS_AEND))[(size_t)bn * WA + hd * 64 + c] = P; ((float*)(a.ws + WS_HEND))[(size_t)bn * WA + hd * 64 + c] = H; }
-    __syncthreads();
-}
-__device__ __forceinline__ void gla_bcum(KArgs& a, int l, int tok0, int h, LAS float* lr_s, LAS float* wg_s, LAS float* bg_s, LAS float* bc_s) {
-    const int tid = otid();
+#pragma unroll
+        for (int k = 0; k < 8; ++k) { const size_t idx = (size_t)(tokbase + t0 + seg * 8 + k) * WA + hd * 64 + c; HLOC[idx] = hl[k] + pl[k] * Hc; ACUM[idx] = pl[k] * Pc; }
+        if (seg == 7) { ((float*)(a.ws + WS_AEND))[(size_t)bn * WA + hd * 64 + c] = pl[7] * Pc; ((float*)(a.ws + WS_HEND))[(size_t)bn * WA + hd * 64 + c] = hl[7] + pl[7] * Hc; }
+    }
+    __syncthreads();
+}
+struct GateRegs { u32x4 lrv; float wg0, wg1, bgv; };
+__device__ __forceinline__ GateRegs gla_gate_issue(KArgs& a, int l, int tok0, int h, int tid) {
+    GateRegs g; g.lrv = (u32x4){0u, 0u, 0u, 0u}; g.wg0 = 0.f; g.wg1 = 0.f; g.bgv = 0.f;
     const bf16_t* PROJ = (const bf16_t*)(a.ws + WS_R1);
-    for (int e = tid; e < 1024; e += NTHREADS) { const int t = e >> 4, r = e & 15; lr_s[e] = bf2f(PROJ[(size_t)(tok0 + t) * NINP + C_LR + r]); }
-    for (int e = tid; e < 768; e += NTHREADS) { const int r = e / 48, d = e % 48; wg_s[e] = a.in[I_GLAWG][(size_t)(l * 16 + r) * 192 + h * 48 + d]; }
-    if (tid < 48) bg_s[tid] = a.in[I_GLABG][(size_t)l * 192 + h * 48 + tid];
-    __syncthreads();
-    for (int e = tid; e < 3072; e += NTHREADS) { const int t = e / 48, d = e % 48; float acc = bg_s[d];
+    if (tid < 128) g.lrv = *(const u32x4*)(PROJ + (size_t)(tok0 + (tid >> 1)) * NINP + C_LR + (tid & 1) * 8);
+    { const int r = tid / 48, d = tid % 48; g.wg0 = a.in[I_GLAWG][(size_t)(l * 16 + r) * 192 + h * 48 + d]; }
+    if (tid < 256) { const int e = tid + 512, r = e / 48, d = e % 48; g.wg1 = a.in[I_GLAWG][(size_t)(l * 16 + r) * 192 + h * 48 + d]; }
+    if (tid < 48) g.bgv = a.in[I_GLABG][(size_t)l * 192 + h * 48 + tid];
+    return g;
+}
+__device__ __forceinline__ void gla_gate_finish(const GateRegs& g, int tid, LAS float* lr_s, LAS float* wg_s, LAS float* bg_s, LAS float* bc_s) {
+    if (tid < 128) st8(lr_s + tid * 8, g.lrv);
+    wg_s[tid] = g.wg0; if (tid < 256) wg_s[tid + 512] = g.wg1; if (tid < 48) bg_s[tid] = g.bgv;
+    __syncthreads();
+#pragma unroll
+    for (int i = 0; i < 6; ++i) { const int e = tid + 512 * i, t = e / 48, d = e % 48; float acc = bg_s[d];
 #pragma unroll
         for (int r = 0; r < 16; ++r) acc += lr_s[t * 16 + r] * wg_s[r * 48 + d];
         const float ls = fminf(acc, 0.f) - log1pf(__expf(-fabsf(acc)));
         bc_s[e] = ls * (1.0f / 16.0f); }
     __syncthreads();
-    if (tid < 48) { float s = 0.f; for (int t = 0; t < 64; ++t) { s += bc_s[t * 48 + tid]; bc_s[t * 48 + tid] = s; } }
+    {
+        const int seg = tid / 48, d = tid % 48; float loc[8]; float s = 0.f;
+        if (tid < 384) {
+#pragma unroll
+            for (int k = 0; k < 8; ++k) { s += bc_s[(seg * 8 + k) * 48 + d]; loc[k] = s; }
+            bg_s[64 + tid] = s; }
+        __syncthreads();
+        if (tid < 384) { float off = 0.f;
+#pragma unroll
+            for (int s2 = 0; s2 < 7; ++s2) { const float v = bg_s[64 + s2 * 48 + d]; if (s2 < seg) off += v; }
+#pragma unroll
+            for (int k = 0; k < 8; ++k) bc_s[(seg * 8 + k) * 48 + d] = loc[k] + off; }
+    }
     __syncthreads();
 }
 __device__ __forceinline__ void gla1(KArgs& a, int l, int item, LAS float* L) {
     const int tid = otid();
     const int h = item & 3, bn = item >> 2, b = bn >> 5, n = bn & 31, tok0 = b * SEQ + n * 64;
     const bf16_t* PROJ = (const bf16_t*)(a.ws + WS_R1);
-    LAS float* lr_s = L; LAS float* wg_s = L + 1024; LAS float* bg_s = L + 1792; LAS float* bc_s = L + 1856; LAS float* k_s = L + 4928; LAS float* v_s = L + 8000;
-    for (int e = tid; e < 3072; e += NTHREADS) { const int t = e / 48, d = e % 48; k_s[e] = bf2f(PROJ[(size_t)(tok0 + t) * NINP + C_K + h * 48 + d]); }
-    for (int e = tid; e < 6144; e += NTHREADS) { const int t = e / 96, c = e % 96; v_s[e] = bf2f(PROJ[(size_t)(tok0 + t) * NINP + C_V + h * 96 + c]); }
-    gla_bcum(a, l, tok0, h, lr_s, wg_s, bg_s, bc_s);
-    for (int e = tid; e < 3072; e += NTHREADS) { const int d = e % 48; k_s[e] *= __expf(bc_s[63 * 48 + d] - bc_s[e]); }
+    LAS float* lr_s = L; LAS float* wg_s = L + 1024; LAS float* bg_s = L + 1792; LAS float* bc_s = L + 2240; LAS float* k_s = L + 5312; LAS float* v_s = L + 8384;
+    const GateRegs g = gla_gate_issue(a, l, tok0, h, tid);
+    const u32x4 z = {0u, 0u, 0u, 0u}; u32x4 kv = z, vv0 = z, vv1 = z;
+    if (tid < 384) kv = *(const u32x4*)(PROJ + (size_t)(tok0 + tid / 6) * NINP + C_K + h * 48 + (tid % 6) * 8);
+    vv0 = *(const u32x4*)(PROJ + (size_t)(tok0 + tid / 12) * NINP + C_V + h * 96 + (tid % 12) * 8);
+    if (tid < 256) { const int e = tid + 512; vv1 = *(const u32x4*)(PROJ + (size_t)(tok0 + e / 12) * NINP + C_V + h * 96 + (e % 12) * 8); }
+    if (tid < 384) st8(k_s + tid * 8, kv);
+    st8(v_s + tid * 8, vv0); if (tid < 256) st8(v_s + (tid + 512) * 8, vv1);
+    gla_gate_finish(g, tid, lr_s, wg_s, bg_s, bc_s);
+#pragma unroll
+    for (int i = 0; i < 6; ++i) { const int e = tid + 512 * i, d = e % 48; k_s[e] *= __expf(bc_s[63 * 48 + d] - bc_s[e]); }
     __syncthreads();
     { const int dg = tid >> 5, eg = tid & 31; float acc[3][3];
 #pragma unroll
       for (int x = 0; x < 3; ++x)
 #pragma unroll
           for (int y = 0; y < 3; ++y) acc[x][y] = 0.f;
-      for (int t = 0; t < 64; ++t) { float kv[3], vv[3];
-#pragma unroll
-          for (int x = 0; x < 3; ++x) { kv[x] = k_s[t * 48 + dg + 16 * x]; vv[x] = v_s[t * 96 + eg + 32 * x]; }
+#pragma unroll 8
+      for (int t = 0; t < 64; ++t) { float kq[3], vq[3];
+#pragma unroll
+          for (int x = 0; x < 3; ++x) { kq[x] = k_s[t * 48 + dg + 16 * x]; vq[x] = v_s[t * 96 + eg + 32 * x]; }
 #pragma unroll
           for (int x = 0; x < 3; ++x)
 #pragma unroll
-              for (int y = 0; y < 3; ++y) acc[x][y] += kv[x] * vv[y]; }
+              for (int y = 0; y < 3; ++y) acc[x][y] += kq[x] * vq[y]; }
       float* U = (float*)(a.ws + WS_U) + (size_t)(bn * 4 + h) * 4608;
 #pragma unroll
       for (int x = 0; x < 3; ++x)
@@ -536,21 +604,45 @@
     const int b = item >> 6, ck = item & 63, t0 = ck * 32, tokbase = b * SEQ;
     const bf16_t* PROJ = (const bf16_t*)(a.ws + WS_R1);
     bf16_t* CAT = (bf16_t*)(a.ws + WS_CAT);
-    for (int e = tid; e < 62 * 256; e += NTHREADS) { const int r = e >> 8, c = e & 255, s = t0 - 30 + r; float v = 0.f;
-        if (s >= 0) { const bf16_t* p = PROJ + (size_t)(tokbase + s) * NINP; v = bf2f(p[C_CA + c]) * sigmoidf_(bf2f(p[C_CG + c])); }
-        L[e] = v; }
-    __syncthreads();
-    { const int c = tid & 255, half = tid >> 8;
-      float w[31];
-#pragma unroll
-      for (int k = 0; k < 31; ++k) w[k] = a.in[I_CVW][(size_t)(l * 31 + k) * WCV + c];
-      const float bias = a.in[I_CVB][(size_t)l * WCV + c], gg = a.in[I_CVGG][(size_t)l * WCV + c], gb = a.in[I_CVGB][(size_t)l * WCV + c];
-      for (int tt = 0; tt < 16; ++tt) { const int t = half * 16 + tt; float u = bias;
-#pragma unroll
-          for (int k = 0; k < 31; ++k) u += w[k] * L[(t + k) * 256 + c];
-          const float mean = wave_sum(u) * (1.f / 64.f); const float dv = u - mean; const float var = wave_sum(dv * dv) * (1.f / 64.f);
-          const float un = dv * (1.0f / sqrtf(var + EPS)) * gg + gb;
-          CAT[(size_t)(tokbase + t0 + t) * D + 768 + c] = (bf16_t)f2bf(siluf_(un)); }
+    {
+        const u32x4 z = {0u, 0u, 0u, 0u}; u32x4 av[4], gv[4];
+#pragma unroll
+        for (int i = 0; i < 4; ++i) { const int e = tid + 512 * i, r = e >> 5, v = e & 31, s = t0 - 30 + r; av[i] = z; gv[i] = z;
+            if (e < 62 * 32 && s >= 0) { const bf16_t* p = PROJ + (size_t)(tokbase + s) * NINP + v * 8; av[i] = *(const u32x4*)(p + C_CA); gv[i] = *(const u32x4*)(p + C_CG); } }
+#pragma unroll
+        for (int i = 0; i < 4; ++i) { const int e = tid + 512 * i;
+            if (e < 62 * 32) { f32x4 al, ah, gl, gh; unpack8(av[i], al, ah); unpack8(gv[i], gl, gh);
+#pragma unroll
+                for (int j = 0; j < 4; ++j) { al[j] *= sigmoidf_(gl[j]); ah[j] *= sigmoidf_(gh[j]); }
+                *(LAS f32x4*)(L + e * 8) = al; *(LAS f32x4*)(L + e * 8 + 4) = ah; } }
+    }
+    const int c = tid & 255, half = tid >> 8;
+    float w[31];
+#pragma unroll
+    for (int k = 0; k < 31; ++k) w[k] = a.in[I_CVW][(size_t)(l * 31 + k) * WCV + c];
+    const float bias = a.in[I_CVB][(size_t)l * WCV + c], gg = a.in[I_CVGG][(size_t)l * WCV + c], gb = a.in[I_CVGB][(size_t)l * WCV + c];
+    __syncthreads();
+    for (int tq = 0; tq < 4; ++tq) { const int t = half * 16 + tq * 4; float u[4] = {bias, bias, bias, bias};
+#pragma unroll
+        for (int r = 0; r < 34; ++r) { const float x = L[(t + r) * 256 + c];
+#pragma unroll
+            for (int q = 0; q < 4; ++q) { if (r - q >= 0 && r - q < 31) u[q] += w[r - q] * x; } }
+        float mean[4], dv[4], var[4];
+#pragma unroll
+        for (int q = 0; q < 4; ++q) mean[q] = u[q];
+#pragma unroll
+        for (int o = 1; o < 64; o <<= 1) {
+#pragma unroll
+            for (int q = 0; q < 4; ++q) mean[q] += __shfl_xor(mean[q], o); }
+#pragma unroll
+        for (int q = 0; q < 4; ++q) { dv[q] = u[q] - mean[q] * (1.f / 64.f); var[q] = dv[q] * dv[q]; }
+#pragma unroll
+        for (int o = 1; o < 64; o <<= 1) {
+#pragma unroll
+            for (int q = 0; q < 4; ++q) var[q] += __shfl_xor(var[q], o); }
+#pragma unroll
+        for (int q = 0; q < 4; ++q) { const float un = dv[q] * (1.0f / sqrtf(var[q] * (1.f / 64.f) + EPS)) * gg + gb;
+            CAT[(size_t)(tokbase + t0 + t + q) * D + 768 + c] = (bf16_t)f2bf(siluf_(un)); }
     }
     __syncthreads();
 }
@@ -573,25 +665,43 @@
 }
 __device__ __forceinline__ void rg_final(KArgs& a) {
     const int g = blockIdx.x * NTHREADS + otid(), NT = gridDim.x * NTHREADS;
-    const float* HLOC = (const float*)(a.ws + WS_HLOC); const float* ACUM = (const float*)(a.ws + WS_ACUM); const float* CIN = (const float*)(a.ws + WS_CIN);
+    const f32x4* HLOC = (const f32x4*)(a.ws + WS_HLOC); const f32x4* ACUM = (const f32x4*)(a.ws + WS_ACUM); const f32x4* CIN = (const f32x4*)(a.ws + WS_CIN);
     const bf16_t* PROJ = (const bf16_t*)(a.ws + WS_R1); bf16_t* CAT = (bf16_t*)(a.ws + WS_CAT);
-    for (int e = g; e < MTOK * WA; e += NT) { const int t = e / WA, c = e % WA;
-        const float h = HLOC[e] + ACUM[e] * CIN[(size_t)(t >> 6) * WA + c];
-        const float ya = bf2f(PROJ[(size_t)t * NINP + C_YA + c]);
-        CAT[(size_t)t * D + c] = (bf16_t)f2bf(h * gelu_tanh(ya)); }
+    constexpr int NV = MTOK * (WA / 4);
+    for (int e0 = g; e0 < NV; e0 += 4 * NT) {
+        f32x4 hv[4], av[4], cv[4]; u32x2 yv[4];
+#pragma unroll
+        for (int i = 0; i < 4; ++i) { const int e = e0 + i * NT; if (e < NV) { const int t = e / 96, c4 = e % 96;
+            hv[i] = HLOC[e]; av[i] = ACUM[e]; cv[i] = CIN[(t >> 6) * 96 + c4]; yv[i] = *(const u32x2*)(PROJ + (size_t)t * NINP + C_YA + c4 * 4); } }
+#pragma unroll
+        for (int i = 0; i < 4; ++i) { const int e = e0 + i * NT; if (e < NV) { const int t = e / 96, c4 = e % 96;
+            const f32x4 h = hv[i] + av[i] * cv[i];
+            const float y0 = __uint_as_float(yv[i].x << 16), y1 = __uint_as_float(yv[i].x & 0xffff0000u), y2 = __uint_as_float(yv[i].y << 16), y3 = __uint_as_float(yv[i].y & 0xffff0000u);
+            u32x2 o; o.x = pk2(h[0] * gelu_tanh(y0), h[1] * gelu_tanh(y1)); o.y = pk2(h[2] * gelu_tanh(y2), h[3] * gelu_tanh(y3));
+            *(u32x2*)(CAT + (size_t)t * D + c4 * 4) = o; } }
+    }
 }
 __device__ __forceinline__ void gla3(KArgs& a, int l, int item, LAS float* L) {
     const int tid = otid();
     const int h = item & 3, bn = item >> 2, b = bn >> 5, n = bn & 31, tok0 = b * SEQ + n * 64;
     const bf16_t* PROJ = (const bf16_t*)(a.ws + WS_R1); bf16_t* CAT = (bf16_t*)(a.ws + WS_CAT);
-    LAS float* lr_s = L; LAS float* wg_s = L + 1024; LAS float* bg_s = L + 1792; LAS float* bc_s = L + 1856; LAS float* q_s = L + 4928; LAS float* k_s = L + 8256;
-    LAS float* v_s = L + 11584; LAS float* sp_s = L + 17728; LAS float* sc_s = L + 22336;
-    for (int e = tid; e < 3072; e += NTHREADS) { const int t = e / 48, d = e % 48; const bf16_t* p = PROJ + (size_t)(tok0 + t) * NINP + h * 48 + d;
-        q_s[t * 52 + d] = bf2f(p[C_Q]); k_s[t * 52 + d] = bf2f(p[C_K]); }
-    for (int e = tid; e < 6144; e += NTHREADS) { const int t = e / 96, c = e % 96; v_s[e] = bf2f(PROJ[(size_t)(tok0 + t) * NINP + C_V + h * 96 + c]); }
-    { const float* U = (const float*)(a.ws + WS_U) + (size_t)(bn * 4 + h) * 4608; for (int e = tid; e < 4608; e += NTHREADS) sp_s[e] = U[e]; }
-    gla_bcum(a, l, tok0, h, lr_s, wg_s, bg_s, bc_s);
-    for (int e = tid; e < 3072; e += NTHREADS) { const int t = e / 48, d = e % 48; const float bc = bc_s[e];
+    LAS float* lr_s = L; LAS float* wg_s = L + 1024; LAS float* bg_s = L + 1792; LAS float* bc_s = L + 2240; LAS float* q_s = L + 5312; LAS float* k_s = L + 8640;
+    LAS float* v_s = L + 11968; LAS float* sp_s = L + 18112; LAS float* sc_s = L + 22720;
+    const GateRegs g = gla_gate_issue(a, l, tok0, h, tid);
+    {
+        const u32x4 z = {0u, 0u, 0u, 0u}; u32x4 qv = z, kv = z, vv0 = z, vv1 = z; const f32x4 zf = {0.f, 0.f, 0.f, 0.f}; f32x4 s0, s1, s2 = zf;
+        if (tid < 384) { const bf16_t* p = PROJ + (size_t)(tok0 + tid / 6) * NINP + h * 48 + (tid % 6) * 8; qv = *(const u32x4*)(p + C_Q); kv = *(const u32x4*)(p + C_K); }
+        vv0 = *(const u32x4*)(PROJ + (size_t)(tok0 + tid / 12) * NINP + C_V + h * 96 + (tid % 12) * 8);
+        if (tid < 256) { const int e = tid + 512; vv1 = *(const u32x4*)(PROJ + (size_t)(tok0 + e / 12) * NINP + C_V + h * 96 + (e % 12) * 8); }
+        const f32x4* U4 = (const f32x4*)((const float*)(a.ws + WS_U) + (size_t)(bn * 4 + h) * 4608);
+        s0 = U4[tid]; s1 = U4[tid + 512]; if (tid < 128) s2 = U4[tid + 1024];
+        if (tid < 384) { st8(q_s + (tid / 6) * 52 + (tid % 6) * 8, qv); st8(k_s + (tid / 6) * 52 + (tid % 6) * 8, kv); }
+        st8(v_s + tid * 8, vv0); if (tid < 256) st8(v_s + (tid + 512) * 8, vv1);
+        *(LAS f32x4*)(sp_s + tid * 4) = s0; *(LAS f32x4*)(sp_s + (tid + 512) * 4) = s1; if (tid < 128) *(LAS f32x4*)(sp_s + (tid + 1024) * 4) = s2;
+    }
+    gla_gate_finish(g, tid, lr_s, wg_s, bg_s, bc_s);
+#pragma unroll
+    for (int i = 0; i < 6; ++i) { const int e = tid + 512 * i, t = e / 48, d = e % 48; const float bc = bc_s[e];
         q_s[t * 52 + d] *= 0.14433756729740643f * __expf(bc); k_s[t * 52 + d] *= __expf(-bc); }
     __syncthreads();
     { const int ig = tid >> 4, jg = tid & 15; float acc[2][4];
@@ -599,7 +709,7 @@
       for (int x = 0; x < 2; ++x)
 #pragma unroll
           for (int y = 0; y < 4; ++y) acc[x][y] = 0.f;
-#pragma unroll 4
+#pragma unroll 3
       for (int d4 = 0; d4 < 12; ++d4) {
           f32x4 qv[2], kv[4];
 #pragma unroll
@@ -618,10 +728,12 @@
     }
     __syncthreads();
     { const int ig = tid >> 5, eg = tid & 31; float acc[4][3];
+      float gate[4][3];
 #pragma unroll
       for (int x = 0; x < 4; ++x)
 #pragma unroll
-          for (int y = 0; y < 3; ++y) acc[x][y] = 0.f;
+          for (int y = 0; y < 3; ++y) { acc[x][y] = 0.f; gate[x][y] = bf2f(PROJ[(size_t)(tok0 + ig + 16 * x) * NINP + C_G + h * 96 + eg + 32 * y]); }
+#pragma unroll 2
       for (int j4 = 0; j4 < 16; ++j4) {
           f32x4 s4[4];
 #pragma unroll
@@ -635,6 +747,7 @@
 #pragma unroll
                   for (int y = 0; y < 3; ++y) acc[x][y] += s4[x][jj] * vv[y]; }
       }
+#pragma unroll 2
       for (int d4 = 0; d4 < 12; ++d4) {
           f32x4 q4[4];
 #pragma unroll
@@ -649,6 +762,9 @@
                   for (int y = 0; y < 3; ++y) acc[x][y] += q4[x][dd] * sv[y]; }
       }
       const float* ng = a.in[I_GLANG] + (size_t)l * 96;
+      float ngv[3];
+#pragma unroll
+      for (int y = 0; y < 3; ++y) ngv[y] = ng[eg + 32 * y];
 #pragma unroll
       for (int x = 0; x < 4; ++x) { const int i = ig + 16 * x;
           float ss = acc[x][0] * acc[x][0] + acc[x][1] * acc[x][1] + acc[x][2] * acc[x][2];
@@ -657,12 +773,12 @@
           const float r = 1.0f / sqrtf(ss * (1.f / 96.f) + EPS);
 #pragma unroll
           for (int y = 0; y < 3; ++y) { const int e = eg + 32 * y;
-              const float gate = bf2f(PROJ[(size_t)(tok0 + i) * NINP + C_G + h * 96 + e]);
-              CAT[(size_t)(tok0 + i) * D + WA + h * 96 + e] = (bf16_t)f2bf(acc[x][y] * r * ng[e] * siluf_(gate)); } }
-    }
-    __syncthreads();
-}
-
+              CAT[(size_t)(tok0 + i) * D + WA + h * 96 + e] = (bf16_t)f2bf(acc[x][y] * r * ngv[y] * siluf_(gate[x][y])); } }
+    }
+    __syncthreads();
+}
+
+#define PROBE_MASK 0
 constexpr int PH_PER_LAYER = 17, N_PHASES = 1 + DEPTH * PH_PER_LAYER;
 
 __device__ __forceinline__ void run_phase(KArgs& a, int p, LAS unsigned char* lds) {
@@ -752,6 +868,10 @@
         KArgs* ap = (KArgs*)__builtin_amdgcn_kernarg_segment_ptr();
         asm volatile("" : "+s"(ap));
         run_phase(*ap, p, lds);
+#if PROBE_MASK
+        { const int s_ = p > 0 ? (p - 1) % PH_PER_LAYER : -1;
+          if (s_ >= 0 && ((PROBE_MASK >> s_) & 1)) { __syncthreads(); run_phase(*ap, p, lds); } }
+#endif
         if (p + 1 < ph_hi) {
             if (p == ph_lo) { grid.sync(); xb = xcd_barrier_post(barw, st); }
             else xcd_barrier(xb);
```

After: 5.483 ms. -8.0%, faster.
